# Kernel tuning notes

Measured on AMD Instinct MI355X. Metric: run time of the kernel, lower is better.

Reference implementation:

```python
import jax, jax.numpy as jnp
from jax import lax
import numpy as np


D_MODEL = 1024
BATCH = 16
SEQ = 2048
DEPTH = 1

CHUNK = 64
Q_BLOCK = 128
MLA_HEADS = 8
QK_NOPE_DIM = 64
QK_ROPE_DIM = 32
V_HEAD_DIM = 64
Q_LORA_RANK = 256
KV_LORA_RANK = 128
ATTN_WIDTH = MLA_HEADS * V_HEAD_DIM
CONV_WIDTH = D_MODEL - ATTN_WIDTH
CONV_GROUPS = 8
SHORT_CONV_K = 3
D_FF = 2816
FFN_CONV_K = 3
ROPE_THETA = 10000.0
RMS_EPS = 1e-6
LN_EPS = 1e-5
DEEPNORM_ALPHA = (2.0 * DEPTH) ** 0.25
DEEPNORM_BETA = (8.0 * DEPTH) ** -0.25
IN_PROJ_WIDTH = Q_LORA_RANK + KV_LORA_RANK + QK_ROPE_DIM + 3 * CONV_WIDTH


def layer_norm(x, g=None, b=None):
    xf = x.astype(jnp.float32)
    mu = jnp.mean(xf, axis=-1, keepdims=True)
    var = jnp.mean(jnp.square(xf - mu), axis=-1, keepdims=True)
    y = (xf - mu) * lax.rsqrt(var + LN_EPS)
    if g is not None:
        y = y * g.astype(jnp.float32) + b.astype(jnp.float32)
    return y.astype(x.dtype)


def rms_norm(x, g):
    xf = x.astype(jnp.float32)
    y = xf * lax.rsqrt(jnp.mean(jnp.square(xf), axis=-1, keepdims=True) + RMS_EPS)
    return (y * g.astype(jnp.float32)).astype(x.dtype)


def group_rms_norm(y, n_groups, g):
    B, S, W = y.shape
    yf = y.reshape(B, S, n_groups, W // n_groups).astype(jnp.float32)
    yf = yf * lax.rsqrt(jnp.mean(jnp.square(yf), axis=-1, keepdims=True) + RMS_EPS)
    return (yf.reshape(B, S, W) * g.astype(jnp.float32)).astype(y.dtype)


def rope_cos_sin(positions, dim, dtype):
    inv_freq = ROPE_THETA ** (-jnp.arange(0, dim, 2, dtype=jnp.float32) / dim)
    ang = positions.astype(jnp.float32)[..., None] * inv_freq
    return jnp.cos(ang).astype(dtype), jnp.sin(ang).astype(dtype)


def apply_rope(x, cos, sin):
    x1, x2 = jnp.split(x, 2, axis=-1)
    return jnp.concatenate([x1 * cos - x2 * sin, x2 * cos + x1 * sin], axis=-1)


def causal_dwconv(u, w, b):
    K = w.shape[0]
    S = u.shape[1]
    up = jnp.pad(u, ((0, 0), (K - 1, 0), (0, 0)))
    y = b
    for k in range(K):
        y = y + w[k] * up[:, k:k + S]
    return y


def chunk_causal_mla_attention(q_nope, q_rope, k_nope, k_rope, v):
    B, S, H, _ = q_nope.shape
    nb = S // Q_BLOCK
    scale = (QK_NOPE_DIM + QK_ROPE_DIM) ** -0.5
    key_chunk = jnp.arange(S) // CHUNK

    def to_blocks(t):
        return t.reshape((B, nb, Q_BLOCK) + t.shape[2:]).swapaxes(0, 1)

    def block(args):
        qn, qr, bi = args
        s = (jnp.einsum('bqhd,bkhd->bhqk', qn, k_nope)
             + jnp.einsum('bqhr,bkr->bhqk', qr, k_rope)).astype(jnp.float32) * scale
        q_chunk = (bi * Q_BLOCK + jnp.arange(Q_BLOCK)) // CHUNK
        allowed = key_chunk[None, :] <= q_chunk[:, None]
        s = jnp.where(allowed[None, None], s, -1e30)
        p = jax.nn.softmax(s, axis=-1).astype(v.dtype)
        return jnp.einsum('bhqk,bkhd->bqhd', p, v)

    out = lax.map(block, (to_blocks(q_nope), to_blocks(q_rope), jnp.arange(nb)))
    return out.swapaxes(0, 1).reshape(B, S, H * V_HEAD_DIM)


def hybrid_mixer(h, cos, sin, w_in, q_norm_g, w_q_up, kv_norm_g, w_kv_up,
                 conv_w, conv_b, out_norm_g, w_out):
    B, S, _ = h.shape
    proj = h @ w_in
    splits = np.cumsum([Q_LORA_RANK, KV_LORA_RANK, QK_ROPE_DIM, CONV_WIDTH, CONV_WIDTH]).tolist()
    c_q, c_kv, k_rope_raw, gate_b, gate_c, conv_v = jnp.split(proj, splits, axis=-1)

    q = (rms_norm(c_q, q_norm_g) @ w_q_up).reshape(B, S, MLA_HEADS, QK_NOPE_DIM + QK_ROPE_DIM)
    q_nope, q_rope = q[..., :QK_NOPE_DIM], q[..., QK_NOPE_DIM:]
    q_rope = apply_rope(q_rope, cos[:, :, None, :], sin[:, :, None, :])
    kv = (rms_norm(c_kv, kv_norm_g) @ w_kv_up).reshape(B, S, MLA_HEADS, QK_NOPE_DIM + V_HEAD_DIM)
    k_nope, v = kv[..., :QK_NOPE_DIM], kv[..., QK_NOPE_DIM:]
    k_rope = apply_rope(k_rope_raw, cos, sin)
    y_attn = chunk_causal_mla_attention(q_nope, q_rope, k_nope, k_rope, v)

    y_conv = gate_b * causal_dwconv(gate_c * conv_v, conv_w, conv_b)

    y = jnp.concatenate([group_rms_norm(y_attn, MLA_HEADS, out_norm_g[:ATTN_WIDTH]),
                         group_rms_norm(y_conv, CONV_GROUPS, out_norm_g[ATTN_WIDTH:])], axis=-1)
    return y @ w_out


def conv_ffn(h, w_up, ffn_conv_w, ffn_conv_b, w_down):
    u = causal_dwconv(h @ w_up, ffn_conv_w, ffn_conv_b)
    g, val = jnp.split(u, 2, axis=-1)
    return (jax.nn.silu(g) * val) @ w_down


def setup_inputs(seed: int = 0) -> dict:
    key = jax.random.key(seed)
    ks = jax.random.split(key, 24)
    L, D = DEPTH, D_MODEL

    def nrm(k, shape, scale):
        return jax.random.normal(k, shape, jnp.float32) * scale

    def gain(k, shape):
        return 1.0 + 0.02 * jax.random.normal(k, shape, jnp.float32)

    offsets = jax.random.randint(ks[2], (BATCH,), 0, 4096, dtype=jnp.int32)
    positions = offsets[:, None] + jnp.arange(SEQ, dtype=jnp.int32)[None, :]
    return {
        'x': nrm(ks[0], (BATCH, SEQ, D), 1.0),
        'c': nrm(ks[1], (BATCH, D), 1.0),
        'positions': positions,
        'w_ada': nrm(ks[3], (L, D, 6 * D), D ** -0.5),
        'b_ada': nrm(ks[4], (L, 6 * D), 0.02),
        'w_in': nrm(ks[5], (L, D, IN_PROJ_WIDTH), D ** -0.5),
        'q_norm_g': gain(ks[6], (L, Q_LORA_RANK)),
        'w_q_up': nrm(ks[7], (L, Q_LORA_RANK, MLA_HEADS * (QK_NOPE_DIM + QK_ROPE_DIM)), Q_LORA_RANK ** -0.5),
        'kv_norm_g': gain(ks[8], (L, KV_LORA_RANK)),
        'w_kv_up': nrm(ks[9], (L, KV_LORA_RANK, MLA_HEADS * (QK_NOPE_DIM + V_HEAD_DIM)), KV_LORA_RANK ** -0.5),
        'conv_w': nrm(ks[10], (L, SHORT_CONV_K, CONV_WIDTH), SHORT_CONV_K ** -0.5),
        'conv_b': nrm(ks[11], (L, CONV_WIDTH), 0.02),
        'out_norm_g': gain(ks[12], (L, D)),
        'w_out': nrm(ks[13], (L, D, D), D ** -0.5 * DEEPNORM_BETA),
        'ln1_g': gain(ks[14], (L, D)),
        'ln1_b': nrm(ks[15], (L, D), 0.02),
        'w_up': nrm(ks[16], (L, D, 2 * D_FF), D ** -0.5),
        'ffn_conv_w': nrm(ks[17], (L, FFN_CONV_K, 2 * D_FF), FFN_CONV_K ** -0.5),
        'ffn_conv_b': nrm(ks[18], (L, 2 * D_FF), 0.02),
        'w_down': nrm(ks[19], (L, D_FF, D), D_FF ** -0.5 * DEEPNORM_BETA),
        'ln2_g': gain(ks[20], (L, D)),
        'ln2_b': nrm(ks[21], (L, D), 0.02),
    }


def reference(x, c, positions, w_ada, b_ada, w_in, q_norm_g, w_q_up, kv_norm_g, w_kv_up,
              conv_w, conv_b, out_norm_g, w_out, ln1_g, ln1_b, w_up, ffn_conv_w, ffn_conv_b,
              w_down, ln2_g, ln2_b):
    cos, sin = rope_cos_sin(positions, QK_ROPE_DIM, x.dtype)
    c_act = jax.nn.silu(c)
    for l in range(DEPTH):
        mod = c_act @ w_ada[l] + b_ada[l]
        shift_m, scale_m, gate_m, shift_f, scale_f, gate_f = [m[:, None, :] for m in jnp.split(mod, 6, axis=-1)]
        h = layer_norm(x) * (1.0 + scale_m) + shift_m
        mix = hybrid_mixer(h, cos, sin, w_in[l], q_norm_g[l], w_q_up[l], kv_norm_g[l], w_kv_up[l],
                           conv_w[l], conv_b[l], out_norm_g[l], w_out[l])
        x = layer_norm(DEEPNORM_ALPHA * x + gate_m * mix, ln1_g[l], ln1_b[l])
        h = layer_norm(x) * (1.0 + scale_f) + shift_f
        ff = conv_ffn(h, w_up[l], ffn_conv_w[l], ffn_conv_b[l], w_down[l])
        x = layer_norm(DEEPNORM_ALPHA * x + gate_f * ff, ln2_g[l], ln2_b[l])
    return x
```

## Files before the change

kernel.hip:

```cpp
#include <hip/hip_runtime.h>
#include <cstdio>
#include <cstdint>

#define LAS __attribute__((address_space(3)))
#define GAS __attribute__((address_space(1)))
typedef unsigned short bf16_t;
typedef short bf16x8 __attribute__((ext_vector_type(8)));
typedef short s16x4 __attribute__((ext_vector_type(4)));
typedef float f32x4 __attribute__((ext_vector_type(4)));
typedef float f32x2 __attribute__((ext_vector_type(2)));
typedef float f32x16 __attribute__((ext_vector_type(16)));
typedef unsigned u32x4 __attribute__((ext_vector_type(4)));
typedef unsigned u32x2 __attribute__((ext_vector_type(2)));
typedef GAS unsigned gu32;

#ifndef MK_N_LAUNCHES
#define MK_N_LAUNCHES 1
#endif

constexpr int D = 1024, NB = 16, SEQ = 2048, T = NB * SEQ, NH = 8, DFF = 2816, UPW = 2 * DFF;
constexpr int PW = 1024;
constexpr int G1N = 2048;
constexpr int QW = 768, INW = 1952;
constexpr float ALPHA = 1.189207115002721f;
constexpr float QSCALE = 0.10206207261596575f * 1.4426950408889634f;
constexpr float LOG2E = 1.4426950408889634f;

constexpr size_t MiB = 1u << 20;
constexpr size_t WS_CTL = 0, CTL_ZERO_BYTES = 64 * 1024;
constexpr size_t WS_MOD = 1 * MiB;
constexpr size_t WS_ROPE = 2 * MiB;
constexpr size_t WS_SSQQ = 6 * MiB;
constexpr size_t WS_SSQKV = 6 * MiB + 512 * 1024;
constexpr size_t WS_WIN = 8 * MiB;
constexpr size_t WS_WQ = 12 * MiB;
constexpr size_t WS_WKV = 12 * MiB + 512 * 1024;
constexpr size_t WS_WOUT = 13 * MiB;
constexpr size_t WS_WUP = 15 * MiB;
constexpr size_t WS_WDN = 26 * MiB;
constexpr size_t WS_HB = 32 * MiB;
constexpr size_t WS_FF = 32 * MiB;
constexpr size_t WS_P = 96 * MiB;
constexpr size_t WS_U = 160 * MiB;
constexpr size_t WS_MIX = 96 * MiB;
constexpr size_t WS_Q = 224 * MiB;
constexpr size_t WS_KN = 272 * MiB;
constexpr size_t WS_KR = 304 * MiB;
constexpr size_t WS_V = 306 * MiB;
constexpr size_t WS_Y = 338 * MiB;
constexpr size_t WS_X1 = 338 * MiB;
constexpr size_t WS_ACT = 96 * MiB;
constexpr size_t WS_E = 272 * MiB;
constexpr size_t WS_END = 402 * MiB;
constexpr int CW_BAR = 1024;

constexpr int RING_BYTES = 131072, LDSCTL_OFF = RING_BYTES, MISC_OFF = LDSCTL_OFF + 320, LDS_BYTES = 147456;

__device__ __forceinline__ unsigned cvt_pk_bf16(float lo, float hi) { unsigned r; asm volatile("v_cvt_pk_bf16_f32 %0, %1, %2" : "=v"(r) : "v"(lo), "v"(hi)); return r; }
__device__ __forceinline__ float bf_lo(unsigned u) { return __uint_as_float(u << 16); }
__device__ __forceinline__ float bf_hi(unsigned u) { return __uint_as_float(u & 0xffff0000u); }
__device__ __forceinline__ float fexp2(float x) { return __builtin_amdgcn_exp2f(x); }
__device__ __forceinline__ float frcp(float x) { return __builtin_amdgcn_rcpf(x); }
__device__ __forceinline__ float silu_f(float v) { return v * frcp(1.f + fexp2(-LOG2E * v)); }
__device__ __forceinline__ float wave_sum(float v) {
#pragma unroll
    for (int o = 1; o < 64; o <<= 1) v += __shfl_xor(v, o);
    return v;
}

namespace pg8 {
constexpr int BM = 256, BK = 64, HALF = 128, HTB = HALF * BK * 2, STAGE_BYTES = 8 * HTB, NXCD = 8, WGM = 8;
__host__ __device__ __forceinline__ int lds_byte(int r, int c) { const int st = (r >> 4) * 2 + (c >> 5), rr = r & 15, cc = c & 31, ob = rr * 64 + cc * 2; return st * 1024 + (ob ^ (((ob >> 9) & 1) << 5)); }
__host__ __device__ __forceinline__ void stage_rc(int b, int& R, int& C) { const int st = b / 1024, sb = b % 1024, swz = sb ^ (((sb >> 9) & 1) << 5); R = (st >> 1) * 16 + swz / 64; C = (st & 1) * 32 + (swz % 64) / 2; }
__host__ __device__ __forceinline__ int perm32(int rho) { const int n = rho >> 4, i = rho & 15; return 8 * (i >> 2) + 4 * n + (i & 3); }

struct Unit { int pm, pn; };
struct Gemm { const bf16_t* A; int lda; const bf16_t* Bt; int M, N, K; };

struct StaticOrder {
    int nM, nN, nwg, G, c;
    __device__ __forceinline__ void init(int M, int N, int G_, int c_) { nM = M / BM; nN = N / BM; nwg = nM * nN; G = G_; c = c_; }
    __device__ __forceinline__ bool next(int i, Unit& u) const {
        const long L = (long)i * G + c; if (L >= nwg) return false;
        int wgid = (int)L; { const int q = nwg / NXCD, r = nwg % NXCD, xcd = wgid % NXCD, off = wgid / NXCD; wgid = (xcd < r ? xcd * (q + 1) : r * (q + 1) + (xcd - r) * q) + off; }
        const int nig = WGM * nN, gid = wgid / nig, fm = gid * WGM, gsz = (nM - fm) < WGM ? (nM - fm) : WGM;
        u.pm = fm + ((wgid % nig) % gsz); u.pn = (wgid % nig) / gsz; return true;
    }
};

template <class Epi, bool ALIGN_EPI>
__device__ __forceinline__ void gemm_phase(LAS unsigned char* lds, const Gemm g, const StaticOrder& S, const Epi& E) {
    int tid = threadIdx.x; asm volatile("" : "+v"(tid));
    const int wid = __builtin_amdgcn_readfirstlane(tid >> 6), lane = tid & 63, wr = wid >> 2, wc = wid & 3, fr = lane & 15, fq = lane >> 4;
    const int K = g.K, nt = K / BK;
    unsigned voffA[2], voffB[2];
#pragma unroll
    for (int i = 0; i < 2; ++i) { int R, C; stage_rc(tid * 16 + i * 8192, R, C);
        voffA[i] = (unsigned)(R * g.lda + C) * 2u; voffB[i] = (unsigned)(R * K + C) * 2u; }
    const size_t kstep = (size_t)(BK * 2);
    const size_t hstepA = (size_t)HALF * g.lda * 2, hstepB = (size_t)HALF * K * 2;
    const size_t tstepA = 2 * hstepA, tstepB = 2 * hstepB;
    const unsigned ldsw = (unsigned)wid * 1024u;
    const int aoff = lds_byte(wr * 64 + fr, fq * 8), boff = lds_byte(wc * 32 + fr, fq * 8);
#define PG8_SA(b, h) (((b) * 2 + (h)) * HTB)
#define PG8_SB(b, h) ((4 + (b) * 2 + (h)) * HTB)
#define PG8_STAGE(bufoff, gbase, voff) do { _Pragma("unroll") for (int _i = 0; _i < 2; ++_i) \
        __builtin_amdgcn_global_load_lds((const unsigned*)((const char*)(gbase) + (voff)[_i]), (LAS unsigned*)(lds + (bufoff) + ldsw + _i * 8192), 16, 0, 0); } while (0)
#define PG8_LDA(dst, b, h) do { _Pragma("unroll") for (int m = 0; m < 4; ++m) _Pragma("unroll") for (int k = 0; k < 2; ++k) dst[m][k] = *(const LAS bf16x8*)(lds + PG8_SA(b, h) + aoff + m * 2048 + k * 1024); } while (0)
#define PG8_LDB(dst, b, h) do { _Pragma("unroll") for (int n = 0; n < 2; ++n) _Pragma("unroll") for (int k = 0; k < 2; ++k) dst[n][k] = *(const LAS bf16x8*)(lds + PG8_SB(b, h) + boff + n * 2048 + k * 1024); } while (0)
#define PG8_MMA(ai, bj, At, Bt) do { __builtin_amdgcn_s_setprio(1); _Pragma("unroll") for (int m = 0; m < 4; ++m) _Pragma("unroll") for (int n = 0; n < 2; ++n) _Pragma("unroll") for (int k = 0; k < 2; ++k) \
        acc[ai][bj][m][n] = __builtin_amdgcn_mfma_f32_16x16x32_bf16(Bt[n][k], At[m][k], acc[ai][bj][m][n], 0, 0, 0); __builtin_amdgcn_s_setprio(0); } while (0)
#define PG8_WAIT_V(n) asm volatile("s_waitcnt vmcnt(" #n ")" ::: "memory")
#define PG8_WAIT_L(n) asm volatile("s_waitcnt lgkmcnt(" #n ")" ::: "memory")
#define PG8_BAR __builtin_amdgcn_s_barrier()
#define PG8_SCHED __builtin_amdgcn_sched_barrier(0)
    Unit cur, nxt; int ui = 0;
    if (!S.next(0, cur)) return;
    f32x4 acc[2][2][4][2];
#pragma unroll
    for (int a = 0; a < 2; ++a)
#pragma unroll
        for (int b = 0; b < 2; ++b)
#pragma unroll
            for (int m = 0; m < 4; ++m)
#pragma unroll
                for (int n = 0; n < 2; ++n) acc[a][b][m][n] = (f32x4){0.f, 0.f, 0.f, 0.f};
    bf16x8 At[4][2], B0[2][2], B1[2][2];
    const char* cA = (const char*)g.A + (size_t)cur.pm * tstepA; const char* cB = (const char*)g.Bt + (size_t)cur.pn * tstepB;
    if constexpr (Epi::HAS_PREFETCH) E.prefetch(cur, 0, lds, wid, lane);
    PG8_STAGE(PG8_SB(0, 0), cB, voffB); PG8_STAGE(PG8_SB(0, 1), cB + hstepB, voffB); PG8_STAGE(PG8_SA(0, 0), cA, voffA); PG8_STAGE(PG8_SA(0, 1), cA + hstepA, voffA);
    if (wr == 1) PG8_BAR;
    PG8_WAIT_V(2); PG8_BAR;
    PG8_STAGE(PG8_SB(1, 0), cB + kstep, voffB); PG8_STAGE(PG8_SA(1, 0), cA + kstep, voffA); PG8_STAGE(PG8_SB(1, 1), cB + hstepB + kstep, voffB);
    PG8_WAIT_V(6); PG8_BAR;
    for (;;) {
        const bool has_next = S.next(ui + 1, nxt);
        const char* nA = has_next ? (const char*)g.A + (size_t)nxt.pm * tstepA : cA; const char* nB = has_next ? (const char*)g.Bt + (size_t)nxt.pn * tstepB : cB;
#pragma nounroll
        for (int t = 0; t < nt; t += 2) {
            const bool last = (t == nt - 2);
            const char* a1 = cA + (size_t)(t + 1) * kstep;
            const char* a2 = last ? nA : cA + (size_t)(t + 2) * kstep; const char* b2 = last ? nB : cB + (size_t)(t + 2) * kstep;
            const char* a3 = a2 + kstep; const char* b3 = b2 + kstep;
            PG8_LDB(B0, 0, 0); PG8_LDB(B1, 0, 1); PG8_SCHED; PG8_LDA(At, 0, 0); PG8_STAGE(PG8_SA(1, 1), a1 + hstepA, voffA);
            PG8_WAIT_V(8); PG8_WAIT_L(0); PG8_BAR; PG8_MMA(0, 0, At, B0); PG8_MMA(0, 1, At, B1); PG8_BAR; PG8_SCHED;
            PG8_LDA(At, 0, 1); PG8_STAGE(PG8_SB(0, 0), b2, voffB); PG8_STAGE(PG8_SB(0, 1), b2 + hstepB, voffB); PG8_STAGE(PG8_SA(0, 0), a2, voffA);
            PG8_WAIT_V(8); PG8_WAIT_L(0); PG8_BAR; PG8_MMA(1, 0, At, B0); PG8_MMA(1, 1, At, B1); PG8_BAR; PG8_SCHED;
            PG8_LDB(B0, 1, 0); PG8_LDB(B1, 1, 1); PG8_SCHED; PG8_LDA(At, 1, 0); PG8_STAGE(PG8_SA(0, 1), a2 + hstepA, voffA);
            PG8_WAIT_V(8); PG8_WAIT_L(0); PG8_BAR; PG8_MMA(0, 0, At, B0); PG8_MMA(0, 1, At, B1); PG8_BAR; PG8_SCHED;
            PG8_LDA(At, 1, 1); PG8_STAGE(PG8_SB(1, 0), b3, voffB); PG8_STAGE(PG8_SB(1, 1), b3 + hstepB, voffB); PG8_STAGE(PG8_SA(1, 0), a3, voffA);
            PG8_WAIT_V(8); PG8_WAIT_L(0); PG8_BAR; PG8_MMA(1, 0, At, B0); PG8_MMA(1, 1, At, B1); PG8_BAR; PG8_SCHED;
        }
        if constexpr (ALIGN_EPI) { if (wr == 0) PG8_BAR; }
        { int t_e = threadIdx.x; asm volatile("" : "+v"(t_e)); const int fr_e = t_e & 15, fq_e = (t_e >> 4) & 3;
          if constexpr (Epi::HAS_PREFETCH) { if (has_next) E.prefetch(nxt, (ui + 1) & 1, lds, wid, t_e & 63); E.run(acc, cur, wr, wc, fr_e, fq_e, lds, ui & 1); }
          else E(acc, cur, wr, wc, fr_e, fq_e); }
        if (!has_next) break;
#pragma unroll
        for (int a = 0; a < 2; ++a)
#pragma unroll
            for (int b = 0; b < 2; ++b)
#pragma unroll
                for (int m = 0; m < 4; ++m)
#pragma unroll
                    for (int n = 0; n < 2; ++n) acc[a][b][m][n] = (f32x4){0.f, 0.f, 0.f, 0.f};
        cur = nxt; cA = nA; cB = nB; ++ui;
        if constexpr (ALIGN_EPI) { if (wr == 1) PG8_BAR; }
    }
    PG8_WAIT_V(0);
    if constexpr (!ALIGN_EPI) { if (wr == 0) PG8_BAR; }
    PG8_BAR;
#undef PG8_SA
#undef PG8_SB
#undef PG8_STAGE
#undef PG8_LDA
#undef PG8_LDB
#undef PG8_MMA
#undef PG8_WAIT_V
#undef PG8_WAIT_L
#undef PG8_BAR
#undef PG8_SCHED
}

typedef f32x4 Acc[2][2][4][2];

struct EpiStore { static constexpr bool HAS_PREFETCH = false;
    bf16_t* O; int ldc;
    __device__ __forceinline__ void operator()(const Acc& acc, const Unit& u, int wr, int wc, int fr, int fq) const {
        const int row0 = u.pm * BM + wr * 64 + fr, col0 = u.pn * BM + wc * 32 + 8 * fq;
#pragma unroll
        for (int ai = 0; ai < 2; ++ai)
#pragma unroll
            for (int m = 0; m < 4; ++m) { bf16_t* rowp = O + (size_t)(row0 + ai * HALF + m * 16) * ldc + col0;
#pragma unroll
                for (int bj = 0; bj < 2; ++bj) { const f32x4 v0 = acc[ai][bj][m][0], v1 = acc[ai][bj][m][1];
                    u32x4 w; w.x = cvt_pk_bf16(v0[0], v0[1]); w.y = cvt_pk_bf16(v0[2], v0[3]); w.z = cvt_pk_bf16(v1[0], v1[1]); w.w = cvt_pk_bf16(v1[2], v1[3]);
                    *(u32x4*)(rowp + bj * HALF) = w; } }
    }
};

struct EpiP { static constexpr bool HAS_PREFETCH = false, AFTER_DRAIN = false;
    bf16_t* O; bf16_t* U; float* ssq_q; float* ssq_kv;
    __device__ __forceinline__ void operator()(const Acc& acc, const Unit& u, int wr, int wc, int fr, int fq) const {
        const int row0 = u.pm * BM + wr * 64 + fr;
        if (u.pn >= 4) {
            bf16_t* ucol = U + 128 * (u.pn - 4) + 32 * wc + 8 * fq;
#pragma unroll
            for (int ai = 0; ai < 2; ++ai)
#pragma unroll
                for (int m = 0; m < 4; ++m) { const f32x4 v0 = acc[ai][0][m][0] * acc[ai][1][m][0], v1 = acc[ai][0][m][1] * acc[ai][1][m][1];
                    u32x4 w; w.x = cvt_pk_bf16(v0[0], v0[1]); w.y = cvt_pk_bf16(v0[2], v0[3]); w.z = cvt_pk_bf16(v1[0], v1[1]); w.w = cvt_pk_bf16(v1[2], v1[3]);
                    *(u32x4*)(ucol + (size_t)(row0 + ai * HALF + m * 16) * 512) = w; }
            return;
        }
        EpiStore st{O, PW}; st(acc, u, wr, wc, fr, fq);
        if (u.pn <= 1) {
            float* dst = (u.pn == 0) ? ssq_q : ssq_kv;
#pragma unroll
            for (int ai = 0; ai < 2; ++ai)
#pragma unroll
                for (int m = 0; m < 4; ++m) { float s = 0.f;
#pragma unroll
                    for (int n = 0; n < 2; ++n) { const f32x4 a = acc[ai][0][m][n]; s += (a[0] * a[0] + a[1] * a[1]) + (a[2] * a[2] + a[3] * a[3]); }
                    if (u.pn == 0) {
#pragma unroll
                        for (int n = 0; n < 2; ++n) { const f32x4 a = acc[ai][1][m][n]; s += (a[0] * a[0] + a[1] * a[1]) + (a[2] * a[2] + a[3] * a[3]); } }
                    s += __shfl_xor(s, 16); s += __shfl_xor(s, 32);
                    if (fq == 0) dst[(size_t)(row0 + ai * HALF + m * 16) * 4 + wc] = s; }
        }
    }
};

struct EpiQ { static constexpr bool HAS_PREFETCH = false, AFTER_DRAIN = false;
    bf16_t* Q; const float* ssq; const float* rope;
    __device__ __forceinline__ void operator()(const Acc& acc, const Unit& u, int wr, int wc, int fr, int fq) const {
        const int row0 = u.pm * BM + wr * 64 + fr;
        float f[2][4];
        { f32x4 sp[2][4];
#pragma unroll
          for (int ai = 0; ai < 2; ++ai)
#pragma unroll
              for (int m = 0; m < 4; ++m) sp[ai][m] = *(const f32x4*)(ssq + (size_t)(row0 + ai * HALF + m * 16) * 4);
#pragma unroll
          for (int ai = 0; ai < 2; ++ai)
#pragma unroll
              for (int m = 0; m < 4; ++m) f[ai][m] = rsqrtf(((sp[ai][m][0] + sp[ai][m][1]) + (sp[ai][m][2] + sp[ai][m][3])) * (1.f / 256.f) + 1e-6f) * QSCALE; }
#pragma unroll
        for (int bj = 0; bj < 2; ++bj) { const int g = 8 * u.pn + 4 * bj + wc; const bool is_rope = (g % 3) == 2;
            bf16_t* qcol = Q + 32 * g;
            if (!is_rope) {
#pragma unroll
                for (int ai = 0; ai < 2; ++ai)
#pragma unroll
                    for (int m = 0; m < 4; ++m) { const int t = row0 + ai * HALF + m * 16;
                        const f32x4 v0 = acc[ai][bj][m][0] * f[ai][m], v1 = acc[ai][bj][m][1] * f[ai][m];
                        u32x4 w; w.x = cvt_pk_bf16(v0[0], v0[1]); w.y = cvt_pk_bf16(v0[2], v0[3]); w.z = cvt_pk_bf16(v1[0], v1[1]); w.w = cvt_pk_bf16(v1[2], v1[3]);
                        *(u32x4*)(qcol + (size_t)t * QW + 8 * fq) = w; }
            } else {
#pragma unroll
                for (int ai = 0; ai < 2; ++ai) { f32x4 cs[4], sn[4];
#pragma unroll
                    for (int m = 0; m < 4; ++m) { const int t = row0 + ai * HALF + m * 16; cs[m] = *(const f32x4*)(rope + (size_t)t * 32 + 4 * fq); sn[m] = *(const f32x4*)(rope + (size_t)t * 32 + 16 + 4 * fq); }
#pragma unroll
                    for (int m = 0; m < 4; ++m) { const int t = row0 + ai * HALF + m * 16;
                        const f32x4 a0 = acc[ai][bj][m][0], a1 = acc[ai][bj][m][1];
                        const f32x4 o1 = (a0 * cs[m] - a1 * sn[m]) * f[ai][m], o2 = (a1 * cs[m] + a0 * sn[m]) * f[ai][m];
                        u32x2 w1, w2; w1.x = cvt_pk_bf16(o1[0], o1[1]); w1.y = cvt_pk_bf16(o1[2], o1[3]); w2.x = cvt_pk_bf16(o2[0], o2[1]); w2.y = cvt_pk_bf16(o2[2], o2[3]);
                        *(u32x2*)(qcol + (size_t)t * QW + 4 * fq) = w1; *(u32x2*)(qcol + (size_t)t * QW + 16 + 4 * fq) = w2; }
                    asm volatile("" ::: "memory"); }
            } }
    }
};

struct EpiKV { static constexpr bool HAS_PREFETCH = false, AFTER_DRAIN = false;
    bf16_t* KN; bf16_t* V; const float* ssq;
    __device__ __forceinline__ void operator()(const Acc& acc, const Unit& u, int wr, int wc, int fr, int fq) const {
        const int row0 = u.pm * BM + wr * 64 + fr; const int b = u.pm >> 3;
        float f[2][4];
        { f32x4 sp[2][4];
#pragma unroll
          for (int ai = 0; ai < 2; ++ai)
#pragma unroll
              for (int m = 0; m < 4; ++m) sp[ai][m] = *(const f32x4*)(ssq + (size_t)(row0 + ai * HALF + m * 16) * 4);
#pragma unroll
          for (int ai = 0; ai < 2; ++ai)
#pragma unroll
              for (int m = 0; m < 4; ++m) f[ai][m] = rsqrtf(((sp[ai][m][0] + sp[ai][m][1]) + (sp[ai][m][2] + sp[ai][m][3])) * (1.f / 128.f) + 1e-6f); }
#pragma unroll
        for (int bj = 0; bj < 2; ++bj) { const int g = 8 * u.pn + 4 * bj + wc, head = g >> 2, part = g & 3;
            char* base = (part < 2) ? (char*)KN + (4 * part + fq) * 1024 + fr * 16 : (char*)V + (part - 2) * 4096 + fr * 64 + fq * 16;
            const int mstep = (part < 2) ? 256 : 1024;
            base += (size_t)(b * 8 + head) * 32 * 8192;
#pragma unroll
            for (int ai = 0; ai < 2; ++ai) { const int tile = (4 * u.pm + 2 * ai + wr) & 31;
#pragma unroll
                for (int m = 0; m < 4; ++m) {
                    const f32x4 v0 = acc[ai][bj][m][0] * f[ai][m], v1 = acc[ai][bj][m][1] * f[ai][m];
                    u32x4 w; w.x = cvt_pk_bf16(v0[0], v0[1]); w.y = cvt_pk_bf16(v0[2], v0[3]); w.z = cvt_pk_bf16(v1[0], v1[1]); w.w = cvt_pk_bf16(v1[2], v1[3]);
                    *(u32x4*)(base + (size_t)tile * 8192 + m * mstep) = w; } } }
    }
};

template <int CTRL> __device__ __forceinline__ float dppf(float v) { return __builtin_bit_cast(float, __builtin_amdgcn_update_dpp(0, __builtin_bit_cast(int, v), CTRL, 0xf, 0xf, true)); }
template <int CTRL> __device__ __forceinline__ f32x4 dpp4(f32x4 v) { f32x4 r; r[0] = dppf<CTRL>(v[0]); r[1] = dppf<CTRL>(v[1]); r[2] = dppf<CTRL>(v[2]); r[3] = dppf<CTRL>(v[3]); return r; }

constexpr int CW_LDS = RING_BYTES + 1024;
struct EpiUp { static constexpr bool HAS_PREFETCH = true;
    bf16_t* ACT; float* E; const float* cw; const float* cb;
    __device__ __forceinline__ void prefetch(const Unit& u, int buf, LAS unsigned char* lds, int wid, int lane) const {
        if (wid < 4) { const float* base = (wid < 3) ? cw + (size_t)wid * UPW : cb;
            const float* src = base + 128 * u.pn + ((lane & 32) ? DFF : 0) + 4 * (lane & 31);
            __builtin_amdgcn_global_load_lds((const unsigned*)src, (LAS unsigned*)(lds + CW_LDS + buf * 4096 + wid * 1024), 16, 0, 0); }
    }
    __device__ __forceinline__ void run(const Acc& acc, const Unit& u, int wr, int wc, int fr, int fq, LAS unsigned char* lds, int buf) const {
        const int cl = 32 * wc + 8 * fq;
        const int cbase = 128 * u.pn + cl;
        const LAS float* wl = (const LAS float*)(lds + CW_LDS + buf * 4096) + cl;
        u32x2 res0[2][4];
#pragma unroll
        for (int n = 0; n < 2; ++n) { const int c0 = cbase + 4 * n;
            const f32x4 wg0 = *(const LAS f32x4*)(wl + 4 * n), wg1 = *(const LAS f32x4*)(wl + 256 + 4 * n), wg2 = *(const LAS f32x4*)(wl + 512 + 4 * n), bg = *(const LAS f32x4*)(wl + 768 + 4 * n);
            const f32x4 wv0 = *(const LAS f32x4*)(wl + 128 + 4 * n), wv1 = *(const LAS f32x4*)(wl + 384 + 4 * n), wv2 = *(const LAS f32x4*)(wl + 640 + 4 * n), bv = *(const LAS f32x4*)(wl + 896 + 4 * n);
#pragma unroll
            for (int ai = 0; ai < 2; ++ai) { f32x4 pg1 = {0.f, 0.f, 0.f, 0.f}, pg2 = pg1, pv1 = pg1, pv2 = pg1;
                const int blk = 4 * u.pm + 2 * ai + wr;
#pragma unroll
                for (int m = 0; m < 4; ++m) { const f32x4 gcur = acc[ai][0][m][n], vcur = acc[ai][1][m][n];
                    const f32x4 rg1 = dpp4<0x121>(gcur), rg2 = dpp4<0x122>(gcur), rv1 = dpp4<0x121>(vcur), rv2 = dpp4<0x122>(vcur);
                    const f32x4 g1 = (fr >= 1) ? rg1 : pg1, g2 = (fr >= 2) ? rg2 : pg2, v1 = (fr >= 1) ? rv1 : pv1, v2 = (fr >= 2) ? rv2 : pv2;
                    const f32x4 cg = bg + wg0 * g2 + wg1 * g1 + wg2 * gcur, cv = bv + wv0 * v2 + wv1 * v1 + wv2 * vcur;
                    f32x4 a; a[0] = silu_f(cg[0]) * cv[0]; a[1] = silu_f(cg[1]) * cv[1]; a[2] = silu_f(cg[2]) * cv[2]; a[3] = silu_f(cg[3]) * cv[3];
                    u32x2 w; w.x = cvt_pk_bf16(a[0], a[1]); w.y = cvt_pk_bf16(a[2], a[3]);
                    const int t = u.pm * BM + ai * HALF + wr * 64 + m * 16 + fr;
                    if (n == 0) res0[ai][m] = w;
                    else if (!(m == 0 && fr < 2)) { u32x4 o; o.x = res0[ai][m].x; o.y = res0[ai][m].y; o.z = w.x; o.w = w.y; *(u32x4*)(ACT + (size_t)t * DFF + cbase) = o; }
                    if (m == 0 && fr < 2) { float* e = E + ((size_t)blk * 4 + fr) * UPW + c0; *(f32x4*)e = gcur; *(f32x4*)(e + DFF) = vcur; }
                    if (m == 3 && fr >= 14) { float* e = E + ((size_t)blk * 4 + 2 + (fr - 14)) * UPW + c0; *(f32x4*)e = gcur; *(f32x4*)(e + DFF) = vcur; }
                    pg1 = rg1; pg2 = rg2; pv1 = rv1; pv2 = rv2; } } }
    }
};
}

namespace att {
constexpr int NSLOT = 3, K_OFF = 0, KSLOT = 12288, V_OFF = NSLOT * KSLOT, VSLOT = 8192, WS_OFF = V_OFF + NSLOT * VSLOT, OST_OFF = WS_OFF + 8 * 256, LDS_END = OST_OFF + 8 * 8192;
static_assert(LDS_END <= RING_BYTES, "attention LDS");
__device__ __forceinline__ int crow(int r, int hi) { return (r & 3) + 8 * (r >> 2) + 4 * hi; }
typedef short v4i16_t __attribute__((ext_vector_type(4)));
__device__ __forceinline__ s16x4 vtr(const LAS unsigned char* p) { return __builtin_bit_cast(s16x4, __builtin_amdgcn_ds_read_tr16_b64_v4i16((LAS v4i16_t*)p)); }
__device__ __forceinline__ void glds(const char* src, LAS unsigned char* dst) { unsigned keep; const unsigned d = (unsigned)__builtin_amdgcn_readfirstlane((int)(unsigned)(uintptr_t)dst);
    asm volatile("s_mov_b32 %0, m0\n\ts_mov_b32 m0, %2\n\ts_nop 0\n\tglobal_load_lds_dwordx4 %1, off\n\ts_mov_b32 m0, %0" : "=&s"(keep) : "v"(src), "s"(d) : "memory"); }
__device__ __forceinline__ float max3f(float a, float b, float c) { float r; asm("v_max3_f32 %0, %1, %2, %3" : "=v"(r) : "v"(a), "v"(b), "v"(c)); return r; }
__device__ __forceinline__ float max2f(float a, float b) { float r; asm("v_max_f32_e32 %0, %1, %2" : "=v"(r) : "v"(a), "v"(b)); return r; }
__device__ __forceinline__ float fadd_s(float a, float b) { float r; asm("v_add_f32_e32 %0, %1, %2" : "=v"(r) : "v"(a), "v"(b)); return r; }
constexpr float THRL = 4.0f;

struct AUnit { int b, h, qb; };
__device__ __forceinline__ bool unit_of(int k, int vcu, int G, AUnit& u) {
    const int it = vcu + (k >> 2) * G, r = k & 3; if (it >= 256) return false;
    const int grp = it >> 3, i8 = it & 7, bh = grp * 4 + r; u.b = bh >> 3; u.h = bh & 7;
    u.qb = (r == 0) ? 7 - i8 : (r == 1) ? i8 : (r == 2) ? 7 - (i8 ^ 1) : (i8 ^ 1); return true;
}
__device__ __forceinline__ void attn_phase(int vcu, int G, const bf16_t* Q, const bf16_t* KN, const bf16_t* KR, const bf16_t* V, bf16_t* Y, const float* ong, LAS unsigned char* lds) {
    int tid = threadIdx.x; asm volatile("" : "+v"(tid));
    const int lane = tid & 63, r32 = lane & 31, hi = lane >> 5; const int wid = __builtin_amdgcn_readfirstlane(tid >> 6);
    const int lo16 = wid * 1024 + lane * 16;
    LAS float* wsf = (LAS float*)(lds + WS_OFF + wid * 256);
    const int kl = hi * 1024 + r32 * 16, vl = ((lane >> 4) & 1) * 32 + (lane & 3) * 8 + (4 * hi + ((lane & 15) >> 2)) * 64;
#define ATT_ISSUE(U, tile, slot) do { const size_t bh_ = (size_t)((U).b * 8 + (U).h); \
        glds((const char*)KN + (bh_ * 32 + (tile)) * 8192 + lo16, lds + K_OFF + (slot) * KSLOT + wid * 1024); glds((const char*)V + (bh_ * 32 + (tile)) * 8192 + lo16, lds + V_OFF + (slot) * VSLOT + wid * 1024); \
        if (wid < 4) glds((const char*)KR + ((size_t)(U).b * 32 + (tile)) * 4096 + lo16, lds + K_OFF + (slot) * KSLOT + 8192 + wid * 1024); } while (0)
#define ATT_QLOAD(dst, U) do { const bf16_t* qp_ = Q + (size_t)((U).b * SEQ + 256 * (U).qb + 32 * wid + r32) * QW + 96 * (U).h + 8 * hi; \
        _Pragma("unroll") for (int ks = 0; ks < 6; ++ks) dst[ks] = *(const bf16x8*)(qp_ + 16 * ks); } while (0)
    AUnit cur, nxt;
    if (!unit_of(0, vcu, G, cur)) return;
    bf16x8 qr[6], qn[6];
    ATT_QLOAD(qr, cur);
    asm volatile("" : "+v"(qr[0]), "+v"(qr[1]), "+v"(qr[2]), "+v"(qr[3]), "+v"(qr[4]), "+v"(qr[5]));
    ATT_ISSUE(cur, 0, 0); ATT_ISSUE(cur, 1, 1);
    int slot = 0;
    for (int k = 0;; ++k) {
        const bool has_next = unit_of(k + 1, vcu, G, nxt);
        const int NT = 4 * cur.qb + 4, jmax = 4 * cur.qb + (wid >> 1);
        float mrun = 0.f, lrun = 0.f; f32x16 o[2]; o[0] = f32x16{}; o[1] = f32x16{}; f32x16 negm = f32x16{};
        for (int j = 0; j < NT; ++j) {
            if (j == 0 && k > 0) { if (wid < 4) asm volatile("s_waitcnt vmcnt(13) lgkmcnt(0)\n\ts_barrier" ::: "memory"); else asm volatile("s_waitcnt vmcnt(12) lgkmcnt(0)\n\ts_barrier" ::: "memory"); }
            else if (j + 1 < NT || has_next) { if (wid < 4) asm volatile("s_waitcnt vmcnt(3) lgkmcnt(0)\n\ts_barrier" ::: "memory"); else asm volatile("s_waitcnt vmcnt(2) lgkmcnt(0)\n\ts_barrier" ::: "memory"); }
            else asm volatile("s_waitcnt vmcnt(0) lgkmcnt(0)\n\ts_barrier" ::: "memory");
            { const int s2 = (slot == 0) ? 2 : slot - 1;
              if (j + 2 < NT) ATT_ISSUE(cur, j + 2, s2); else if (has_next) ATT_ISSUE(nxt, j + 2 - NT, s2); }
            if (j == NT - 1 && has_next) ATT_QLOAD(qn, nxt);
            if (j <= jmax) {
                const LAS unsigned char* kp = lds + K_OFF + slot * KSLOT + kl;
                f32x16 p0, p1;
#pragma unroll
                for (int ks = 0; ks < 6; ++ks) { const bf16x8 k0 = *(const LAS bf16x8*)(kp + ks * 2048), k1 = *(const LAS bf16x8*)(kp + ks * 2048 + 512);
                    if (ks == 0) { p0 = __builtin_amdgcn_mfma_f32_32x32x16_bf16(k0, qr[0], negm, 0, 0, 0); p1 = __builtin_amdgcn_mfma_f32_32x32x16_bf16(k1, qr[0], negm, 0, 0, 0); }
                    else { p0 = __builtin_amdgcn_mfma_f32_32x32x16_bf16(k0, qr[ks], p0, 0, 0, 0); p1 = __builtin_amdgcn_mfma_f32_32x32x16_bf16(k1, qr[ks], p1, 0, 0, 0); } }
                float rm;
                { float a = max3f(p0[0], p0[1], p1[0]), c = max3f(p0[2], p0[3], p1[1]); a = max3f(a, p1[2], p1[3]);
#pragma unroll
                  for (int r = 4; r < 16; r += 4) { a = max3f(a, p0[r], p0[r + 1]); c = max3f(c, p0[r + 2], p0[r + 3]); a = max3f(a, p1[r], p1[r + 1]); c = max3f(c, p1[r + 2], p1[r + 3]); }
                  rm = max2f(a, c); rm = max2f(rm, __shfl_xor(rm, 32)); }
                if (j == 0 || __any(rm > THRL)) {
                    const float dl = (j == 0) ? rm : fmaxf(rm, 0.f);
                    mrun += dl;
#pragma unroll
                    for (int r = 0; r < 16; ++r) { p0[r] -= dl; p1[r] -= dl; }
#pragma unroll
                    for (int r = 0; r < 16; ++r) negm[r] = -mrun;
                    if (j != 0) { const float alpha = fexp2(-dl); lrun *= alpha;
                        if (hi == 0) wsf[r32] = alpha;
#pragma unroll
                        for (int r = 0; r < 16; ++r) { const float a_ = wsf[crow(r, hi)]; o[0][r] *= a_; o[1][r] *= a_; } }
                }
#pragma unroll
                for (int r = 0; r < 16; ++r) { p0[r] = fexp2(p0[r]); p1[r] = fexp2(p1[r]); }
                { float s0 = fadd_s(p0[0], p1[0]), s1 = fadd_s(p0[1], p1[1]);
#pragma unroll
                  for (int r = 2; r < 16; r += 2) { s0 = fadd_s(s0, p0[r]); s1 = fadd_s(s1, p0[r + 1]); s0 = fadd_s(s0, p1[r]); s1 = fadd_s(s1, p1[r + 1]); }
                  lrun = fadd_s(lrun, fadd_s(s0, s1)); }
                bf16x8 pa[4];
                { u32x4 w0, w1, w2, w3;
                  w0.x = cvt_pk_bf16(p0[0], p0[1]); w0.y = cvt_pk_bf16(p0[2], p0[3]); w0.z = cvt_pk_bf16(p0[4], p0[5]); w0.w = cvt_pk_bf16(p0[6], p0[7]);
                  w1.x = cvt_pk_bf16(p0[8], p0[9]); w1.y = cvt_pk_bf16(p0[10], p0[11]); w1.z = cvt_pk_bf16(p0[12], p0[13]); w1.w = cvt_pk_bf16(p0[14], p0[15]);
                  w2.x = cvt_pk_bf16(p1[0], p1[1]); w2.y = cvt_pk_bf16(p1[2], p1[3]); w2.z = cvt_pk_bf16(p1[4], p1[5]); w2.w = cvt_pk_bf16(p1[6], p1[7]);
                  w3.x = cvt_pk_bf16(p1[8], p1[9]); w3.y = cvt_pk_bf16(p1[10], p1[11]); w3.z = cvt_pk_bf16(p1[12], p1[13]); w3.w = cvt_pk_bf16(p1[14], p1[15]);
                  pa[0] = __builtin_bit_cast(bf16x8, w0); pa[1] = __builtin_bit_cast(bf16x8, w1); pa[2] = __builtin_bit_cast(bf16x8, w2); pa[3] = __builtin_bit_cast(bf16x8, w3); }
                const LAS unsigned char* vp = lds + V_OFF + slot * VSLOT + vl;
#pragma unroll
                for (int d0 = 0; d0 < 2; ++d0)
#pragma unroll
                    for (int ks = 0; ks < 4; ++ks) { const s16x4 lo = vtr(vp + d0 * 4096 + ks * 1024), hh = vtr(vp + d0 * 4096 + ks * 1024 + 512);
                        const bf16x8 vf = {lo[0], lo[1], lo[2], lo[3], hh[0], hh[1], hh[2], hh[3]};
                        o[d0] = __builtin_amdgcn_mfma_f32_32x32x16_bf16(pa[ks], vf, o[d0], 0, 0, 0); }
            }
            slot = (slot == 2) ? 0 : slot + 1;
        }
        { const float lt = lrun + __shfl_xor(lrun, 32);
          if (hi == 0) wsf[r32] = frcp(lt);
          LAS float* stg = (LAS float*)(lds + OST_OFF + wid * 8192);
#pragma unroll
          for (int r = 0; r < 16; ++r) { const float inv = wsf[crow(r, hi)]; const int orow = crow(r, hi); stg[orow * 64 + r32] = o[0][r] * inv; stg[orow * 64 + 32 + r32] = o[1][r] * inv; }
          const int ch = lane & 7;
          const f32x4 ga = *(const f32x4*)(ong + 64 * cur.h + 8 * ch), gb = *(const f32x4*)(ong + 64 * cur.h + 8 * ch + 4);
          bf16_t* Yw = Y + (size_t)(cur.b * SEQ + 256 * cur.qb + 32 * wid) * D + 64 * cur.h + 8 * ch;
#pragma unroll
          for (int i = 0; i < 4; ++i) { const int row = i * 8 + (lane >> 3);
              const f32x4 va = *(const LAS f32x4*)(stg + row * 64 + 8 * ch), vb = *(const LAS f32x4*)(stg + row * 64 + 8 * ch + 4);
              float ss = (va[0] * va[0] + va[1] * va[1]) + (va[2] * va[2] + va[3] * va[3]) + (vb[0] * vb[0] + vb[1] * vb[1]) + (vb[2] * vb[2] + vb[3] * vb[3]);
              ss += pg8::dppf<0xB1>(ss); ss += pg8::dppf<0x4E>(ss); ss += pg8::dppf<0x141>(ss);
              const float rs = rsqrtf(ss * (1.f / 64.f) + 1e-6f);
              const f32x4 oa = va * rs * ga, ob = vb * rs * gb;
              u32x4 w; w.x = cvt_pk_bf16(oa[0], oa[1]); w.y = cvt_pk_bf16(oa[2], oa[3]); w.z = cvt_pk_bf16(ob[0], ob[1]); w.w = cvt_pk_bf16(ob[2], ob[3]);
              *(u32x4*)(Yw + (size_t)row * D) = w; } }
        if (!has_next) break;
        cur = nxt;
#pragma unroll
        for (int ks = 0; ks < 6; ++ks) qr[ks] = qn[ks];
    }
    asm volatile("s_waitcnt vmcnt(0) lgkmcnt(0)\n\ts_barrier" ::: "memory");
#undef ATT_ISSUE
#undef ATT_QLOAD
}
}

#define XB_TMO      128
#define XB_XCNT(j)  (256  + 64 * (j))
#define XB_XSUB(j)  (1280 + 64 * (j))
#define XB_XGEN(j)  (2304 + 64 * (j))
#define XB_TOP      3328
#define XB_TOPGEN   3392
#define XCD_BAR_WORDS 3456
#define XB_SPIN_CAP (1u << 18)
__device__ __forceinline__ unsigned xb_ld(unsigned* p)              { return __hip_atomic_load(p, __ATOMIC_RELAXED, __HIP_MEMORY_SCOPE_AGENT); }
__device__ __forceinline__ unsigned xb_add(unsigned* p, unsigned v) { return __hip_atomic_fetch_add(p, v, __ATOMIC_RELAXED, __HIP_MEMORY_SCOPE_AGENT); }
__device__ __forceinline__ unsigned xb_xcc_id() { return (unsigned)__builtin_amdgcn_s_getreg((3 << 11) | 20) & 0xFu; }
#define XB_SPIN(cond, bar) do { unsigned _sp = 0; while (cond) { __builtin_amdgcn_s_sleep(1); \
    if ((++_sp & 255u) == 0u) { if (xb_ld(&(bar)[XB_TMO])) break; if (_sp > XB_SPIN_CAP) { atomicAdd(&(bar)[XB_TMO], 1u); break; } } } } while (0)
struct XcdBarrier { unsigned* bar; unsigned x; volatile LAS unsigned* st; };
__device__ __forceinline__ XcdBarrier xcd_barrier_post(unsigned* bar, volatile LAS unsigned* st) {
    XcdBarrier b; b.bar = bar; b.x = xb_xcc_id(); b.st = st;
    if (threadIdx.x == 0) (void)xb_add(&bar[XB_XCNT(b.x)], 1u);
    return b;
}
__device__ __forceinline__ void xcd_barrier_complete(unsigned* bar, unsigned x, unsigned& nloc, unsigned& nx) {
    const unsigned G = gridDim.x * gridDim.y * gridDim.z;
    unsigned sum, cnt, mine, sp = 0u;
    for (;;) {
        sum = 0u; cnt = 0u; mine = 0u;
#pragma unroll
        for (unsigned j = 0; j < 16; ++j) { const unsigned c = xb_ld(&bar[XB_XCNT(j)]); sum += c; cnt += (c > 0u) ? 1u : 0u; mine = (j == x) ? c : mine; }
        if (sum == G) break;
        __builtin_amdgcn_s_sleep(1);
        if ((++sp & 255u) == 0u) { if (xb_ld(&bar[XB_TMO])) break; if (sp > XB_SPIN_CAP) { atomicAdd(&bar[XB_TMO], 1u); break; } }
    }
    nloc = mine > 0u ? mine : 1u; nx = cnt > 0u ? cnt : 1u;
}
__device__ __forceinline__ void xcd_barrier(const XcdBarrier& b) {
    asm volatile("s_waitcnt vmcnt(0)" ::: "memory");
    __syncthreads();
    if (threadIdx.x == 0) {
        unsigned* bar = b.bar;
        __builtin_amdgcn_s_waitcnt(0);
        unsigned nloc = b.st[0], nx = b.st[1];
        if (nloc == 0u) { xcd_barrier_complete(bar, b.x, nloc, nx); b.st[0] = nloc; b.st[1] = nx; }
        const unsigned old = xb_add(&bar[XB_XSUB(b.x)], 1u);
        const unsigned gen = old / nloc;
        if (old + 1u == (gen + 1u) * nloc) {
            __builtin_amdgcn_fence(__ATOMIC_RELEASE, "agent");
            asm volatile("s_waitcnt vmcnt(0)" ::: "memory");
            const unsigned og = xb_add(&bar[XB_TOP], 1u);
            const unsigned tg = og / nx;
            if (og + 1u == (tg + 1u) * nx) xb_add(&bar[XB_TOPGEN], 1u);
            else XB_SPIN(xb_ld(&bar[XB_TOPGEN]) == tg, bar);
            __builtin_amdgcn_fence(__ATOMIC_ACQUIRE, "agent");
            xb_add(&bar[XB_XGEN(b.x)], 1u);
            asm volatile("s_waitcnt vmcnt(0)" ::: "memory");
        } else {
            XB_SPIN(xb_ld(&bar[XB_XGEN(b.x)]) == gen, bar);
            __builtin_amdgcn_fence(__ATOMIC_ACQUIRE, "agent");
            asm volatile("s_waitcnt vmcnt(0)" ::: "memory");
        }
    }
    __syncthreads();
}

struct Args { const float* in[22]; const int* pos; float* out; unsigned char* ws; int ph_lo, ph_hi; };
__constant__ float c_invfreq[16] = {1.0f, 0.5623413251903491f, 0.31622776601683794f, 0.1778279410038923f, 0.1f, 0.05623413251903491f, 0.03162277660168379f, 0.01778279410038923f,
                                    0.01f, 0.005623413251903491f, 0.0031622776601683794f, 0.001778279410038923f, 0.001f, 0.0005623413251903491f, 0.00031622776601683794f, 0.0001778279410038923f};

__device__ __forceinline__ int colmap(int which, int s) {
    const int p = (s & ~31) + pg8::perm32(s & 31);
    switch (which) {
        case 0: { if (s < 1024) return p < 416 ? p : (p < 512 ? -1 : p - 96);
                  const int bj = (s >> 7) & 1, ch = 128 * ((s >> 8) - 4) + 32 * ((s >> 5) & 3) + pg8::perm32(s & 31); return (bj ? 1440 : 928) + ch; }
        case 1: return ((s >> 5) % 3 == 2) ? s : p;
        case 4: { const int pn = s >> 8, bj = (s >> 7) & 1, wc = (s >> 5) & 3; return bj * DFF + 128 * pn + 32 * wc + pg8::perm32(s & 31); }
        default: return p;
    }
}
__device__ __forceinline__ void p0_transpose_item(const float* W, int ldw, int Ksrc, const float* kscale, bf16_t* WT, int Kdst, int which, LAS float* scr, int item, int nblk, int lane) {
    const int kb = item / nblk, nb = item % nblk, k0 = 64 * kb, s0 = 32 * nb;
    const int cm = colmap(which, s0 + (lane & 31));
    float tv[32];
#pragma unroll
    for (int i = 0; i < 32; ++i) { const int k = k0 + 2 * i + (lane >> 5); tv[i] = (cm >= 0 && k < Ksrc) ? W[(size_t)k * ldw + cm] : 0.f; }
    if (kscale) {
#pragma unroll
        for (int i = 0; i < 32; ++i) { const int k = k0 + 2 * i + (lane >> 5); if (k < Ksrc) tv[i] *= kscale[k]; } }
#pragma unroll
    for (int i = 0; i < 32; ++i) scr[(2 * i + (lane >> 5)) * 33 + (lane & 31)] = tv[i];
    asm volatile("s_waitcnt lgkmcnt(0)" ::: "memory");
    const int c = lane & 7;
#pragma unroll
    for (int j = 0; j < 4; ++j) { const int n = (lane >> 3) + 8 * j; const LAS float* s = scr + (8 * c) * 33 + n;
        u32x4 o; o.x = cvt_pk_bf16(s[0 * 33], s[1 * 33]); o.y = cvt_pk_bf16(s[2 * 33], s[3 * 33]); o.z = cvt_pk_bf16(s[4 * 33], s[5 * 33]); o.w = cvt_pk_bf16(s[6 * 33], s[7 * 33]);
        *(u32x4*)(WT + (size_t)(s0 + n) * Kdst + k0 + 8 * c) = o; }
    asm volatile("s_waitcnt lgkmcnt(0)" ::: "memory");
}

constexpr int N_PHASES = 11;
#define OPAQUE_LANE(name) int name##_t = (int)threadIdx.x; asm volatile("" : "+v"(name##_t)); const int name = name##_t & 63

__global__ void __launch_bounds__(512, 2) mk_fwd(Args args) {
    extern __shared__ __attribute__((aligned(16))) unsigned char lds_raw[];
    LAS unsigned char* lds = (LAS unsigned char*)lds_raw;
    volatile LAS unsigned* MISC = (volatile LAS unsigned*)(lds + MISC_OFF);
    const int tid = threadIdx.x, lane = tid & 63, wave = __builtin_amdgcn_readfirstlane(tid >> 6);
    const int G = gridDim.x; const int bx = blockIdx.x; const int vcu = (G % 8 == 0) ? (bx % 8) * (G / 8) + bx / 8 : bx;
    const int gw = vcu * 8 + wave, NGW = G * 8;
    unsigned char* ws = args.ws;
    const float* x = args.in[0]; const float* cvec = args.in[1]; const int* pos = args.pos;
    const float* w_ada = args.in[3]; const float* b_ada = args.in[4]; const float* w_in = args.in[5];
    const float* qg = args.in[6]; const float* w_qup = args.in[7]; const float* kvg = args.in[8]; const float* w_kvup = args.in[9];
    const float* conv_w = args.in[10]; const float* conv_b = args.in[11]; const float* ong = args.in[12]; const float* w_out = args.in[13];
    const float* ln1g = args.in[14]; const float* ln1b = args.in[15]; const float* w_up = args.in[16];
    const float* fcw = args.in[17]; const float* fcb = args.in[18]; const float* w_down = args.in[19];
    const float* ln2g = args.in[20]; const float* ln2b = args.in[21];
    float* out = args.out;
    float* MOD = (float*)(ws + WS_MOD); float* ROPE = (float*)(ws + WS_ROPE); float* SSQQ = (float*)(ws + WS_SSQQ); float* SSQKV = (float*)(ws + WS_SSQKV);
    bf16_t* WIN = (bf16_t*)(ws + WS_WIN); bf16_t* WQ = (bf16_t*)(ws + WS_WQ); bf16_t* WKV = (bf16_t*)(ws + WS_WKV); bf16_t* WOUT = (bf16_t*)(ws + WS_WOUT);
    bf16_t* WUP = (bf16_t*)(ws + WS_WUP); bf16_t* WDN = (bf16_t*)(ws + WS_WDN);
    bf16_t* HB = (bf16_t*)(ws + WS_HB); bf16_t* FF = (bf16_t*)(ws + WS_FF); bf16_t* P = (bf16_t*)(ws + WS_P); bf16_t* MIX = (bf16_t*)(ws + WS_MIX);
    bf16_t* U = (bf16_t*)(ws + WS_U); bf16_t* Qb = (bf16_t*)(ws + WS_Q); bf16_t* KN = (bf16_t*)(ws + WS_KN); bf16_t* KR = (bf16_t*)(ws + WS_KR); bf16_t* Vb = (bf16_t*)(ws + WS_V);
    bf16_t* Y = (bf16_t*)(ws + WS_Y); bf16_t* X1 = (bf16_t*)(ws + WS_X1); bf16_t* ACT = (bf16_t*)(ws + WS_ACT); float* E = (float*)(ws + WS_E);

    for (int u = tid; u < (LDS_BYTES - LDSCTL_OFF) / 4; u += 512) ((LAS unsigned*)(lds + LDSCTL_OFF))[u] = 0u;
    __syncthreads();
    XcdBarrier bar; bar.bar = (unsigned*)(ws + WS_CTL) + CW_BAR; bar.x = 0; bar.st = nullptr;
    if (MK_N_LAUNCHES == 1) bar = xcd_barrier_post((unsigned*)(ws + WS_CTL) + CW_BAR, MISC + 8);
    const int lo = args.ph_lo, hi = args.ph_hi;
#ifndef PH_MASK
#define PH_MASK 0x7ff
#endif
#define IN(k) (((PH_MASK >> (k)) & 1) && lo <= (k) && (k) < hi)
#define SEAM(k) do { if (IN(k) && IN((k) + 1)) xcd_barrier(bar); } while (0)

    if (IN(0)) {
        OPAQUE_LANE(ln);
        if (bx < 192) {
            LAS float* cact = (LAS float*)lds; LAS float* part = (LAS float*)(lds + 65536);
            const int n0 = 32 * bx, c4 = tid & 7, kr = tid >> 3;
            f32x4 wv[16];
#pragma unroll
            for (int i = 0; i < 16; ++i) wv[i] = *(const f32x4*)(w_ada + (size_t)(kr + 64 * i) * 6144 + n0 + 4 * c4);
            for (int i = tid; i < 16 * 1024; i += 512) { const float v = cvec[i]; cact[i] = v * frcp(1.f + fexp2(-LOG2E * v)); }
            __syncthreads();
            f32x4 a[16];
#pragma unroll
            for (int b = 0; b < 16; ++b) a[b] = (f32x4){0.f, 0.f, 0.f, 0.f};
#pragma unroll
            for (int i = 0; i < 16; ++i) { const int k = kr + 64 * i;
#pragma unroll
                for (int b = 0; b < 16; ++b) a[b] += wv[i] * cact[b * 1024 + k];
                if ((i & 1) == 1) asm volatile("" ::: "memory"); }
#pragma unroll
            for (int b = 0; b < 16; ++b)
#pragma unroll
                for (int e = 0; e < 4; ++e) { float v = a[b][e]; v += __shfl_xor(v, 8); v += __shfl_xor(v, 16); v += __shfl_xor(v, 32); a[b][e] = v; }
            if (ln < 8) {
#pragma unroll
                for (int b = 0; b < 16; ++b) *(LAS f32x4*)(part + (wave * 16 + b) * 32 + 4 * c4) = a[b]; }
            __syncthreads();
            { const int b = tid >> 5, col = tid & 31; float s = 0.f;
#pragma unroll
              for (int w8 = 0; w8 < 8; ++w8) s += part[(w8 * 16 + b) * 32 + col];
              MOD[b * 6144 + n0 + col] = s + b_ada[n0 + col]; }
            __syncthreads();
        }
        for (int idx = gw * 64 + ln; idx < T * 16; idx += NGW * 64) { const int t = idx >> 4, i = idx & 15; const float ang = (float)pos[t] * c_invfreq[i];
            ROPE[(size_t)t * 32 + i] = cosf(ang); ROPE[(size_t)t * 32 + 16 + i] = sinf(ang); }
    }
    SEAM(0);
    if (IN(1)) {
        OPAQUE_LANE(ln);
        {
        LAS float* scr = (LAS float*)(lds + wave * 16384);
        constexpr int I0 = 16 * 64, I1 = 4 * 24, I2 = 4 * 32, I3 = 16 * 32, I4 = 16 * 176, I5 = 44 * 32, NIT = I0 + I1 + I2 + I3 + I4 + I5;
        for (int it = gw; it < NIT; it += NGW) {
            int r = it;
            if (r < I0) { p0_transpose_item(w_in, INW, D, nullptr, WIN, D, 0, scr, r, 64, ln); continue; } r -= I0;
            if (r < I1) { p0_transpose_item(w_qup, QW, 256, qg, WQ, 256, 1, scr, r, 24, ln); continue; } r -= I1;
            if (r < I2) { p0_transpose_item(w_kvup, 1024, 128, kvg, WKV, 256, 2, scr, r, 32, ln); continue; } r -= I2;
            if (r < I3) { p0_transpose_item(w_out, D, D, nullptr, WOUT, D, 3, scr, r, 32, ln); continue; } r -= I3;
            if (r < I4) { p0_transpose_item(w_up, UPW, D, nullptr, WUP, D, 4, scr, r, 176, ln); continue; } r -= I4;
            p0_transpose_item(w_down, D, DFF, nullptr, WDN, DFF, 5, scr, r, 32, ln);
        }
            }
        for (int row0 = gw * 16; row0 < T; row0 += NGW * 16) { const int b = row0 / SEQ; const float* mb = MOD + b * 6144;
            f32x4 sc[4], sh[4];
#pragma unroll
            for (int j = 0; j < 4; ++j) { const int col = 4 * ln + 256 * j; sh[j] = *(const f32x4*)(mb + col); sc[j] = *(const f32x4*)(mb + 1024 + col) + 1.f; }
            for (int rr = 0; rr < 16; ++rr) { const int t = row0 + rr; const float* xr = x + (size_t)t * D;
                f32x4 v[4]; float s = 0.f;
#pragma unroll
                for (int j = 0; j < 4; ++j) { v[j] = *(const f32x4*)(xr + 4 * ln + 256 * j); s += (v[j][0] + v[j][1]) + (v[j][2] + v[j][3]); }
                const float mean = wave_sum(s) * (1.f / D); float q = 0.f;
#pragma unroll
                for (int j = 0; j < 4; ++j) { v[j] = v[j] - mean; q += (v[j][0] * v[j][0] + v[j][1] * v[j][1]) + (v[j][2] * v[j][2] + v[j][3] * v[j][3]); }
                const float rstd = rsqrtf(wave_sum(q) * (1.f / D) + 1e-5f);
#pragma unroll
                for (int j = 0; j < 4; ++j) { const f32x4 o = v[j] * rstd * sc[j] + sh[j]; u32x2 w; w.x = cvt_pk_bf16(o[0], o[1]); w.y = cvt_pk_bf16(o[2], o[3]);
                    *(u32x2*)(HB + (size_t)t * D + 4 * ln + 256 * j) = w; } } }
    }
    SEAM(1);
    if (IN(2)) {
        pg8::Gemm g{HB, D, WIN, T, G1N, D}; pg8::StaticOrder S; S.init(T, G1N, G, bx);
        pg8::EpiP E1{P, U, SSQQ, SSQKV};
        pg8::gemm_phase<pg8::EpiP, true>(lds, g, S, E1);
    }
    SEAM(2);
    if (IN(3)) {
        OPAQUE_LANE(ln);
#ifndef P3_MASK
#define P3_MASK 15
#endif
        if (P3_MASK & 1) { pg8::Gemm g{P, PW, WQ, T, QW, 256}; pg8::StaticOrder S; S.init(T, QW, G, bx); pg8::EpiQ E2{Qb, SSQQ, ROPE}; pg8::gemm_phase<pg8::EpiQ, true>(lds, g, S, E2); }
        if (P3_MASK & 2) { pg8::Gemm g{P + 256, PW, WKV, T, 1024, 256}; pg8::StaticOrder S; S.init(T, 1024, G, bx); pg8::EpiKV E3{KN, Vb, SSQKV}; pg8::gemm_phase<pg8::EpiKV, true>(lds, g, S, E3); }
        if (P3_MASK & 4) for (int row0 = gw * 16; row0 < T; row0 += NGW * 16) {
            { const int t = row0 + (ln >> 2), c = ln & 3, i0 = 8 * (c & 1); const bf16_t* pr = P + (size_t)t * PW + 384;
              const u32x4 r1 = *(const u32x4*)(pr + i0), r2 = *(const u32x4*)(pr + 16 + i0);
              const f32x4 ca = *(const f32x4*)(ROPE + (size_t)t * 32 + i0), cb = *(const f32x4*)(ROPE + (size_t)t * 32 + i0 + 4), sa = *(const f32x4*)(ROPE + (size_t)t * 32 + 16 + i0), sb = *(const f32x4*)(ROPE + (size_t)t * 32 + 16 + i0 + 4);
              float ov[8];
#pragma unroll
              for (int e = 0; e < 8; ++e) { const float x1 = (e & 1) ? bf_hi(r1[e >> 1]) : bf_lo(r1[e >> 1]), x2 = (e & 1) ? bf_hi(r2[e >> 1]) : bf_lo(r2[e >> 1]);
                  const float cs = (e < 4) ? ca[e & 3] : cb[e & 3], sn = (e < 4) ? sa[e & 3] : sb[e & 3];
                  ov[e] = (c < 2) ? x1 * cs - x2 * sn : x2 * cs + x1 * sn; }
              u32x4 o; o.x = cvt_pk_bf16(ov[0], ov[1]); o.y = cvt_pk_bf16(ov[2], ov[3]); o.z = cvt_pk_bf16(ov[4], ov[5]); o.w = cvt_pk_bf16(ov[6], ov[7]);
              *(u32x4*)((char*)KR + (size_t)(t >> 6) * 4096 + c * 1024 + (t & 63) * 16) = o; }
            const int c0 = 8 * ln;
            float w0[8], w1[8], w2[8], cb8[8], gn[8];
#pragma unroll
            for (int e = 0; e < 8; ++e) { w0[e] = conv_w[c0 + e]; w1[e] = conv_w[512 + c0 + e]; w2[e] = conv_w[1024 + c0 + e]; cb8[e] = conv_b[c0 + e]; gn[e] = ong[512 + c0 + e]; }
            float um2[8], um1[8];
#pragma unroll
            for (int e = 0; e < 8; ++e) { um2[e] = 0.f; um1[e] = 0.f; }
            if ((row0 % SEQ) != 0) {
                const u32x4 a2 = *(const u32x4*)(U + (size_t)(row0 - 2) * 512 + c0), a1 = *(const u32x4*)(U + (size_t)(row0 - 1) * 512 + c0);
#pragma unroll
                for (int e = 0; e < 4; ++e) { um2[2 * e] = bf_lo(a2[e]); um2[2 * e + 1] = bf_hi(a2[e]); um1[2 * e] = bf_lo(a1[e]); um1[2 * e + 1] = bf_hi(a1[e]); }
            }
            for (int rr = 0; rr < 16; ++rr) { const int t = row0 + rr;
                const u32x4 gb = *(const u32x4*)(P + (size_t)t * PW + 512 + c0), uu = *(const u32x4*)(U + (size_t)t * 512 + c0);
                float u0[8], yv[8]; float ss = 0.f;
#pragma unroll
                for (int e = 0; e < 4; ++e) { u0[2 * e] = bf_lo(uu[e]); u0[2 * e + 1] = bf_hi(uu[e]); }
#pragma unroll
                for (int e = 0; e < 8; ++e) { const float gbe = (e & 1) ? bf_hi(gb[e >> 1]) : bf_lo(gb[e >> 1]);
                    yv[e] = gbe * (cb8[e] + w0[e] * um2[e] + w1[e] * um1[e] + w2[e] * u0[e]); ss += yv[e] * yv[e]; um2[e] = um1[e]; um1[e] = u0[e]; }
                ss += __shfl_xor(ss, 1); ss += __shfl_xor(ss, 2); ss += __shfl_xor(ss, 4);
                const float rs = rsqrtf(ss * (1.f / 64.f) + 1e-6f);
                u32x4 o; o.x = cvt_pk_bf16(yv[0] * rs * gn[0], yv[1] * rs * gn[1]); o.y = cvt_pk_bf16(yv[2] * rs * gn[2], yv[3] * rs * gn[3]);
                o.z = cvt_pk_bf16(yv[4] * rs * gn[4], yv[5] * rs * gn[5]); o.w = cvt_pk_bf16(yv[6] * rs * gn[6], yv[7] * rs * gn[7]);
                *(u32x4*)(Y + (size_t)t * D + 512 + c0) = o; }
        }
    }
    SEAM(3);
    if (IN(4)) {
        att::attn_phase(vcu, G, Qb, KN, KR, Vb, Y, ong, lds);
    }
    SEAM(4);
    if (IN(5)) {
        pg8::Gemm g{Y, D, WOUT, T, D, D}; pg8::StaticOrder S; S.init(T, D, G, bx); pg8::EpiStore E4{MIX, D};
        pg8::gemm_phase<pg8::EpiStore, true>(lds, g, S, E4);
    }
    SEAM(5);
    if (IN(6)) {
        OPAQUE_LANE(ln);
        for (int row0 = gw * 16; row0 < T; row0 += NGW * 16) { const int b = row0 / SEQ; const float* mb = MOD + b * 6144;
            f32x4 gt[4], g1v[4], b1v[4], sc[4], sh[4];
#pragma unroll
            for (int j = 0; j < 4; ++j) { const int col = 4 * ln + 256 * j; gt[j] = *(const f32x4*)(mb + 2048 + col); g1v[j] = *(const f32x4*)(ln1g + col); b1v[j] = *(const f32x4*)(ln1b + col);
                sh[j] = *(const f32x4*)(mb + 3072 + col); sc[j] = *(const f32x4*)(mb + 4096 + col) + 1.f; }
            for (int rr = 0; rr < 16; ++rr) { const int t = row0 + rr;
                f32x4 v[4]; float s = 0.f;
#pragma unroll
                for (int j = 0; j < 4; ++j) { const int col = 4 * ln + 256 * j; const f32x4 xv = *(const f32x4*)(x + (size_t)t * D + col); const u32x2 mw = *(const u32x2*)(MIX + (size_t)t * D + col);
                    const f32x4 mx = {bf_lo(mw.x), bf_hi(mw.x), bf_lo(mw.y), bf_hi(mw.y)};
                    v[j] = xv * ALPHA + gt[j] * mx; s += (v[j][0] + v[j][1]) + (v[j][2] + v[j][3]); }
                float mean = wave_sum(s) * (1.f / D); float q = 0.f;
#pragma unroll
                for (int j = 0; j < 4; ++j) { v[j] = v[j] - mean; q += (v[j][0] * v[j][0] + v[j][1] * v[j][1]) + (v[j][2] * v[j][2] + v[j][3] * v[j][3]); }
                float rstd = rsqrtf(wave_sum(q) * (1.f / D) + 1e-5f);
                s = 0.f;
#pragma unroll
                for (int j = 0; j < 4; ++j) { v[j] = v[j] * rstd * g1v[j] + b1v[j]; u32x2 w; w.x = cvt_pk_bf16(v[j][0], v[j][1]); w.y = cvt_pk_bf16(v[j][2], v[j][3]); *(u32x2*)(X1 + (size_t)t * D + 4 * ln + 256 * j) = w; s += (v[j][0] + v[j][1]) + (v[j][2] + v[j][3]); }
                mean = wave_sum(s) * (1.f / D); q = 0.f;
#pragma unroll
                for (int j = 0; j < 4; ++j) { v[j] = v[j] - mean; q += (v[j][0] * v[j][0] + v[j][1] * v[j][1]) + (v[j][2] * v[j][2] + v[j][3] * v[j][3]); }
                rstd = rsqrtf(wave_sum(q) * (1.f / D) + 1e-5f);
#pragma unroll
                for (int j = 0; j < 4; ++j) { const f32x4 o = v[j] * rstd * sc[j] + sh[j]; u32x2 w; w.x = cvt_pk_bf16(o[0], o[1]); w.y = cvt_pk_bf16(o[2], o[3]);
                    *(u32x2*)(HB + (size_t)t * D + 4 * ln + 256 * j) = w; } } }
    }
    SEAM(6);
    if (IN(7)) {
        pg8::Gemm g{HB, D, WUP, T, UPW, D}; pg8::StaticOrder S; S.init(T, UPW, G, bx); pg8::EpiUp E5{ACT, E, fcw, fcb};
        pg8::gemm_phase<pg8::EpiUp, true>(lds, g, S, E5);
    }
    SEAM(7);
    if (IN(8)) {
        OPAQUE_LANE(ln);
        constexpr int NITEM = 512 * 2 * (DFF / 4);
        for (int it = (gw * 64 + ln); it < NITEM; it += NGW * 64) { const int c4 = it % (DFF / 4), rb = it / (DFF / 4), rr = rb & 1, blk = rb >> 1; const int c0 = 4 * c4;
            const bool first = (blk & 31) == 0;
            const float* e0 = E + ((size_t)blk * 4 + rr) * UPW + c0;
            const float* em1 = (rr == 0) ? E + ((size_t)(blk - 1) * 4 + 3) * UPW + c0 : E + ((size_t)blk * 4 + 0) * UPW + c0;
            const float* em2 = (rr == 0) ? E + ((size_t)(blk - 1) * 4 + 2) * UPW + c0 : E + ((size_t)(blk - 1) * 4 + 3) * UPW + c0;
            const f32x4 z = {0.f, 0.f, 0.f, 0.f};
            const f32x4 g0 = *(const f32x4*)e0, v0 = *(const f32x4*)(e0 + DFF);
            const bool has1 = !(first && rr == 0), has2 = !first;
            const f32x4 g1 = has1 ? *(const f32x4*)em1 : z, v1 = has1 ? *(const f32x4*)(em1 + DFF) : z;
            const f32x4 g2 = has2 ? *(const f32x4*)em2 : z, v2 = has2 ? *(const f32x4*)(em2 + DFF) : z;
            const f32x4 wg0 = *(const f32x4*)(fcw + c0), wg1 = *(const f32x4*)(fcw + UPW + c0), wg2 = *(const f32x4*)(fcw + 2 * UPW + c0), bg = *(const f32x4*)(fcb + c0);
            const f32x4 wv0 = *(const f32x4*)(fcw + DFF + c0), wv1 = *(const f32x4*)(fcw + UPW + DFF + c0), wv2 = *(const f32x4*)(fcw + 2 * UPW + DFF + c0), bv = *(const f32x4*)(fcb + DFF + c0);
            const f32x4 cg = bg + wg0 * g2 + wg1 * g1 + wg2 * g0, cv = bv + wv0 * v2 + wv1 * v1 + wv2 * v0;
            u32x2 w; w.x = cvt_pk_bf16(silu_f(cg[0]) * cv[0], silu_f(cg[1]) * cv[1]); w.y = cvt_pk_bf16(silu_f(cg[2]) * cv[2], silu_f(cg[3]) * cv[3]);
            *(u32x2*)(ACT + (size_t)(64 * blk + rr) * DFF + c0) = w; }
    }
    SEAM(8);
    if (IN(9)) {
        pg8::Gemm g{ACT, DFF, WDN, T, D, DFF}; pg8::StaticOrder S; S.init(T, D, G, bx); pg8::EpiStore E6{FF, D};
        pg8::gemm_phase<pg8::EpiStore, true>(lds, g, S, E6);
    }
    SEAM(9);
    if (IN(10)) {
        OPAQUE_LANE(ln);
        for (int row0 = gw * 16; row0 < T; row0 += NGW * 16) { const int b = row0 / SEQ; const float* mb = MOD + b * 6144;
            f32x4 gt[4], g2v[4], b2v[4];
#pragma unroll
            for (int j = 0; j < 4; ++j) { const int col = 4 * ln + 256 * j; gt[j] = *(const f32x4*)(mb + 5120 + col); g2v[j] = *(const f32x4*)(ln2g + col); b2v[j] = *(const f32x4*)(ln2b + col); }
            for (int rr = 0; rr < 16; ++rr) { const int t = row0 + rr;
                f32x4 v[4]; float s = 0.f;
#pragma unroll
                for (int j = 0; j < 4; ++j) { const int col = 4 * ln + 256 * j; const u32x2 xw = *(const u32x2*)(X1 + (size_t)t * D + col); const f32x4 xv = {bf_lo(xw.x), bf_hi(xw.x), bf_lo(xw.y), bf_hi(xw.y)}; const u32x2 mw = *(const u32x2*)(FF + (size_t)t * D + col);
                    const f32x4 mx = {bf_lo(mw.x), bf_hi(mw.x), bf_lo(mw.y), bf_hi(mw.y)};
                    v[j] = xv * ALPHA + gt[j] * mx; s += (v[j][0] + v[j][1]) + (v[j][2] + v[j][3]); }
                const float mean = wave_sum(s) * (1.f / D); float q = 0.f;
#pragma unroll
                for (int j = 0; j < 4; ++j) { v[j] = v[j] - mean; q += (v[j][0] * v[j][0] + v[j][1] * v[j][1]) + (v[j][2] * v[j][2] + v[j][3] * v[j][3]); }
                const float rstd = rsqrtf(wave_sum(q) * (1.f / D) + 1e-5f);
#pragma unroll
                for (int j = 0; j < 4; ++j) { *(f32x4*)(out + (size_t)t * D + 4 * ln + 256 * j) = v[j] * rstd * g2v[j] + b2v[j]; } } }
    }
#undef IN
#undef SEAM
}

extern "C" void kernel_launch(void* const* d_in, const int* in_sizes, int n_in, void* d_out, int out_size, void* d_ws, size_t ws_size, hipStream_t stream) {
    static int grid = 0;
    if (grid == 0) {
        if (n_in != 22 || in_sizes[0] != T * D || out_size != T * D || ws_size < WS_END) { fprintf(stderr, "kernel_launch: unexpected shapes / workspace (n_in %d, ws %zu)\n", n_in, ws_size); grid = -1; return; }
        int dev = 0, cus = 0, per_cu = 0;
        if (hipGetDevice(&dev) != hipSuccess || hipDeviceGetAttribute(&cus, hipDeviceAttributeMultiprocessorCount, dev) != hipSuccess) { grid = -1; return; }
        if (hipFuncSetAttribute((const void*)mk_fwd, hipFuncAttributeMaxDynamicSharedMemorySize, LDS_BYTES) != hipSuccess) { fprintf(stderr, "kernel_launch: hipFuncSetAttribute failed\n"); grid = -1; return; }
        if (hipOccupancyMaxActiveBlocksPerMultiprocessor(&per_cu, (const void*)mk_fwd, 512, LDS_BYTES) != hipSuccess || per_cu < 1) { fprintf(stderr, "kernel_launch: occupancy query says %d blocks per CU\n", per_cu); (void)hipGetLastError(); grid = -1; return; }
        grid = cus;
    }
    if (grid < 0) return;
    hipMemsetAsync((char*)d_ws + WS_CTL, 0, CTL_ZERO_BYTES, stream);
    Args a{};
    for (int i = 0; i < 22; ++i) a.in[i] = (const float*)d_in[i];
    a.pos = (const int*)d_in[2]; a.out = (float*)d_out; a.ws = (unsigned char*)d_ws;
#if MK_N_LAUNCHES == 1
    a.ph_lo = 0; a.ph_hi = N_PHASES;
    hipLaunchKernelGGL(mk_fwd, dim3(grid), dim3(512), LDS_BYTES, stream, a);
#else
    for (int p = 0; p < N_PHASES; ++p) { a.ph_lo = p; a.ph_hi = p + 1; hipLaunchKernelGGL(mk_fwd, dim3(grid), dim3(512), LDS_BYTES, stream, a); }
#endif
}
```

Baseline: 1.092 ms.

## Merge in-projection conv GEMM with Q/KV up-projections into one mixed-unit GEMM phase

```diff
diff --git a/kernel.hip b/kernel.hip
--- a/kernel.hip
+++ b/kernel.hip
@@ -142,10 +142,13 @@
             const char* a1 = cA + (size_t)(t + 1) * kstep;
             const char* a2 = last ? nA : cA + (size_t)(t + 2) * kstep; const char* b2 = last ? nB : cB + (size_t)(t + 2) * kstep;
             const char* a3 = a2 + kstep; const char* b3 = b2 + kstep;
+            const bool rlx = (Epi::NST > 0) && (t == 0) && (ui > 0);
             PG8_LDB(B0, 0, 0); PG8_LDB(B1, 0, 1); PG8_SCHED; PG8_LDA(At, 0, 0); PG8_STAGE(PG8_SA(1, 1), a1 + hstepA, voffA);
-            PG8_WAIT_V(8); PG8_WAIT_L(0); PG8_BAR; PG8_MMA(0, 0, At, B0); PG8_MMA(0, 1, At, B1); PG8_BAR; PG8_SCHED;
+            if (rlx) { if constexpr (Epi::NST >= 16) PG8_WAIT_V(24); else PG8_WAIT_V(16); } else PG8_WAIT_V(8);
+            PG8_WAIT_L(0); PG8_BAR; PG8_MMA(0, 0, At, B0); PG8_MMA(0, 1, At, B1); PG8_BAR; PG8_SCHED;
             PG8_LDA(At, 0, 1); PG8_STAGE(PG8_SB(0, 0), b2, voffB); PG8_STAGE(PG8_SB(0, 1), b2 + hstepB, voffB); PG8_STAGE(PG8_SA(0, 0), a2, voffA);
-            PG8_WAIT_V(8); PG8_WAIT_L(0); PG8_BAR; PG8_MMA(1, 0, At, B0); PG8_MMA(1, 1, At, B1); PG8_BAR; PG8_SCHED;
+            if (rlx) { if constexpr (Epi::NST >= 16) PG8_WAIT_V(24); else PG8_WAIT_V(16); } else PG8_WAIT_V(8);
+            PG8_WAIT_L(0); PG8_BAR; PG8_MMA(1, 0, At, B0); PG8_MMA(1, 1, At, B1); PG8_BAR; PG8_SCHED;
             PG8_LDB(B0, 1, 0); PG8_LDB(B1, 1, 1); PG8_SCHED; PG8_LDA(At, 1, 0); PG8_STAGE(PG8_SA(0, 1), a2 + hstepA, voffA);
             PG8_WAIT_V(8); PG8_WAIT_L(0); PG8_BAR; PG8_MMA(0, 0, At, B0); PG8_MMA(0, 1, At, B1); PG8_BAR; PG8_SCHED;
             PG8_LDA(At, 1, 1); PG8_STAGE(PG8_SB(1, 0), b3, voffB); PG8_STAGE(PG8_SB(1, 1), b3 + hstepB, voffB); PG8_STAGE(PG8_SA(1, 0), a3, voffA);
@@ -182,9 +185,110 @@
 #undef PG8_SCHED
 }
 
+struct MUnit { const char* A; const char* B; int nt; unsigned kb2; int type; Unit u; };
+template <class Sched, class Disp>
+__device__ __forceinline__ void gemm_multi(LAS unsigned char* lds, const Sched& S, const Disp& E) {
+    int tid = threadIdx.x; asm volatile("" : "+v"(tid));
+    const int wid = __builtin_amdgcn_readfirstlane(tid >> 6), lane = tid & 63, wr = wid >> 2, wc = wid & 3, fr = lane & 15, fq = lane >> 4;
+    unsigned voffA[2], rB[2], cB2[2];
+#pragma unroll
+    for (int i = 0; i < 2; ++i) { int R, C; stage_rc(tid * 16 + i * 8192, R, C); voffA[i] = (unsigned)(R * 1024 + C) * 2u; rB[i] = (unsigned)R; cB2[i] = (unsigned)C * 2u; }
+    const size_t kstep = (size_t)(BK * 2);
+    const size_t hstepA = (size_t)HALF * 1024 * 2;
+    const unsigned ldsw = (unsigned)wid * 1024u;
+    const int aoff = lds_byte(wr * 64 + fr, fq * 8), boff = lds_byte(wc * 32 + fr, fq * 8);
+#define PG8_SA(b, h) (((b) * 2 + (h)) * HTB)
+#define PG8_SB(b, h) ((4 + (b) * 2 + (h)) * HTB)
+#define PG8_STAGE(bufoff, gbase, voff) do { _Pragma("unroll") for (int _i = 0; _i < 2; ++_i) \
+        __builtin_amdgcn_global_load_lds((const unsigned*)((const char*)(gbase) + (voff)[_i]), (LAS unsigned*)(lds + (bufoff) + ldsw + _i * 8192), 16, 0, 0); } while (0)
+#define PG8_LDA(dst, b, h) do { _Pragma("unroll") for (int m = 0; m < 4; ++m) _Pragma("unroll") for (int k = 0; k < 2; ++k) dst[m][k] = *(const LAS bf16x8*)(lds + PG8_SA(b, h) + aoff + m * 2048 + k * 1024); } while (0)
+#define PG8_LDB(dst, b, h) do { _Pragma("unroll") for (int n = 0; n < 2; ++n) _Pragma("unroll") for (int k = 0; k < 2; ++k) dst[n][k] = *(const LAS bf16x8*)(lds + PG8_SB(b, h) + boff + n * 2048 + k * 1024); } while (0)
+#define PG8_MMA(ai, bj, At, Bt) do { __builtin_amdgcn_s_setprio(1); _Pragma("unroll") for (int m = 0; m < 4; ++m) _Pragma("unroll") for (int n = 0; n < 2; ++n) _Pragma("unroll") for (int k = 0; k < 2; ++k) \
+        acc[ai][bj][m][n] = __builtin_amdgcn_mfma_f32_16x16x32_bf16(Bt[n][k], At[m][k], acc[ai][bj][m][n], 0, 0, 0); __builtin_amdgcn_s_setprio(0); } while (0)
+#define PG8_WAIT_V(n) asm volatile("s_waitcnt vmcnt(" #n ")" ::: "memory")
+#define PG8_WAIT_L(n) asm volatile("s_waitcnt lgkmcnt(" #n ")" ::: "memory")
+#define PG8_BAR __builtin_amdgcn_s_barrier()
+#define PG8_SCHED __builtin_amdgcn_sched_barrier(0)
+    MUnit cur, nxt; int ui = 0; int relax = 0;
+    if (!S.next(0, cur)) return;
+    f32x4 acc[2][2][4][2];
+#pragma unroll
+    for (int a = 0; a < 2; ++a)
+#pragma unroll
+        for (int b = 0; b < 2; ++b)
+#pragma unroll
+            for (int m = 0; m < 4; ++m)
+#pragma unroll
+                for (int n = 0; n < 2; ++n) acc[a][b][m][n] = (f32x4){0.f, 0.f, 0.f, 0.f};
+    bf16x8 At[4][2], B0[2][2], B1[2][2];
+    const char* cA = cur.A; const char* cB = cur.B;
+    E.prefetch(cur, 0, lds, wid, lane);
+    unsigned voffB[2]; voffB[0] = rB[0] * cur.kb2 + cB2[0]; voffB[1] = rB[1] * cur.kb2 + cB2[1];
+    size_t hstepB = (size_t)HALF * cur.kb2;
+    PG8_STAGE(PG8_SB(0, 0), cB, voffB); PG8_STAGE(PG8_SB(0, 1), cB + hstepB, voffB); PG8_STAGE(PG8_SA(0, 0), cA, voffA); PG8_STAGE(PG8_SA(0, 1), cA + hstepA, voffA);
+    if (wr == 1) PG8_BAR;
+    PG8_WAIT_V(2); PG8_BAR;
+    PG8_STAGE(PG8_SB(1, 0), cB + kstep, voffB); PG8_STAGE(PG8_SA(1, 0), cA + kstep, voffA); PG8_STAGE(PG8_SB(1, 1), cB + hstepB + kstep, voffB);
+    PG8_WAIT_V(6); PG8_BAR;
+    for (;;) {
+        const bool has_next = S.next(ui + 1, nxt);
+        if (!has_next) nxt = cur;
+        const char* nA = nxt.A; const char* nB = nxt.B;
+        unsigned nvoffB[2]; nvoffB[0] = rB[0] * nxt.kb2 + cB2[0]; nvoffB[1] = rB[1] * nxt.kb2 + cB2[1];
+        const size_t nhstepB = (size_t)HALF * nxt.kb2;
+        const int nt = cur.nt;
+#pragma nounroll
+        for (int t = 0; t < nt; t += 2) {
+            const bool last = (t == nt - 2);
+            const char* a1 = cA + (size_t)(t + 1) * kstep;
+            const char* a2 = last ? nA : cA + (size_t)(t + 2) * kstep; const char* b2 = last ? nB : cB + (size_t)(t + 2) * kstep;
+            const char* a3 = a2 + kstep; const char* b3 = b2 + kstep;
+            unsigned vB2[2]; vB2[0] = last ? nvoffB[0] : voffB[0]; vB2[1] = last ? nvoffB[1] : voffB[1];
+            const size_t hB2 = last ? nhstepB : hstepB;
+            const int rlx = (t == 0) ? relax : 0;
+            PG8_LDB(B0, 0, 0); PG8_LDB(B1, 0, 1); PG8_SCHED; PG8_LDA(At, 0, 0); PG8_STAGE(PG8_SA(1, 1), a1 + hstepA, voffA);
+            if (rlx >= 16) PG8_WAIT_V(24); else if (rlx >= 8) PG8_WAIT_V(16); else PG8_WAIT_V(8);
+            PG8_WAIT_L(0); PG8_BAR; PG8_MMA(0, 0, At, B0); PG8_MMA(0, 1, At, B1); PG8_BAR; PG8_SCHED;
+            PG8_LDA(At, 0, 1); PG8_STAGE(PG8_SB(0, 0), b2, vB2); PG8_STAGE(PG8_SB(0, 1), b2 + hB2, vB2); PG8_STAGE(PG8_SA(0, 0), a2, voffA);
+            if (rlx >= 16) PG8_WAIT_V(24); else if (rlx >= 8) PG8_WAIT_V(16); else PG8_WAIT_V(8);
+            PG8_WAIT_L(0); PG8_BAR; PG8_MMA(1, 0, At, B0); PG8_MMA(1, 1, At, B1); PG8_BAR; PG8_SCHED;
+            PG8_LDB(B0, 1, 0); PG8_LDB(B1, 1, 1); PG8_SCHED; PG8_LDA(At, 1, 0); PG8_STAGE(PG8_SA(0, 1), a2 + hstepA, voffA);
+            PG8_WAIT_V(8); PG8_WAIT_L(0); PG8_BAR; PG8_MMA(0, 0, At, B0); PG8_MMA(0, 1, At, B1); PG8_BAR; PG8_SCHED;
+            PG8_LDA(At, 1, 1); PG8_STAGE(PG8_SB(1, 0), b3, vB2); PG8_STAGE(PG8_SB(1, 1), b3 + hB2, vB2); PG8_STAGE(PG8_SA(1, 0), a3, voffA);
+            PG8_WAIT_V(8); PG8_WAIT_L(0); PG8_BAR; PG8_MMA(1, 0, At, B0); PG8_MMA(1, 1, At, B1); PG8_BAR; PG8_SCHED;
+        }
+        if (wr == 0) PG8_BAR;
+        { int t_e = threadIdx.x; asm volatile("" : "+v"(t_e)); if (has_next) E.prefetch(nxt, (ui + 1) & 1, lds, wid, t_e & 63); E(acc, cur, wr, wc, t_e & 15, (t_e >> 4) & 3, lds, ui & 1); }
+        if (!has_next) break;
+#pragma unroll
+        for (int a = 0; a < 2; ++a)
+#pragma unroll
+            for (int b = 0; b < 2; ++b)
+#pragma unroll
+                for (int m = 0; m < 4; ++m)
+#pragma unroll
+                    for (int n = 0; n < 2; ++n) acc[a][b][m][n] = (f32x4){0.f, 0.f, 0.f, 0.f};
+        relax = (cur.type == 0 && cur.u.pn >= 4) ? 8 : 16;
+        cur = nxt; cA = nA; cB = nB; voffB[0] = nvoffB[0]; voffB[1] = nvoffB[1]; hstepB = nhstepB; ++ui;
+        if (wr == 1) PG8_BAR;
+    }
+    PG8_WAIT_V(0);
+    PG8_BAR;
+#undef PG8_SA
+#undef PG8_SB
+#undef PG8_STAGE
+#undef PG8_LDA
+#undef PG8_LDB
+#undef PG8_MMA
+#undef PG8_WAIT_V
+#undef PG8_WAIT_L
+#undef PG8_BAR
+#undef PG8_SCHED
+}
+
 typedef f32x4 Acc[2][2][4][2];
 
-struct EpiStore { static constexpr bool HAS_PREFETCH = false;
+struct EpiStore { static constexpr bool HAS_PREFETCH = false; static constexpr int NST = 16;
     bf16_t* O; int ldc;
     __device__ __forceinline__ void operator()(const Acc& acc, const Unit& u, int wr, int wc, int fr, int fq) const {
         const int row0 = u.pm * BM + wr * 64 + fr, col0 = u.pn * BM + wc * 32 + 8 * fq;
@@ -199,7 +303,7 @@
     }
 };
 
-struct EpiP { static constexpr bool HAS_PREFETCH = false, AFTER_DRAIN = false;
+struct EpiP { static constexpr bool HAS_PREFETCH = false, AFTER_DRAIN = false; static constexpr int NST = 8;
     bf16_t* O; bf16_t* U; float* ssq_q; float* ssq_kv;
     __device__ __forceinline__ void operator()(const Acc& acc, const Unit& u, int wr, int wc, int fr, int fq) const {
         const int row0 = u.pm * BM + wr * 64 + fr;
@@ -231,7 +335,7 @@
     }
 };
 
-struct EpiQ { static constexpr bool HAS_PREFETCH = false, AFTER_DRAIN = false;
+struct EpiQ { static constexpr bool HAS_PREFETCH = false, AFTER_DRAIN = false; static constexpr int NST = 0;
     bf16_t* Q; const float* ssq; const float* rope;
     __device__ __forceinline__ void operator()(const Acc& acc, const Unit& u, int wr, int wc, int fr, int fq) const {
         const int row0 = u.pm * BM + wr * 64 + fr;
@@ -272,20 +376,17 @@
     }
 };
 
-struct EpiKV { static constexpr bool HAS_PREFETCH = false, AFTER_DRAIN = false;
-    bf16_t* KN; bf16_t* V; const float* ssq;
-    __device__ __forceinline__ void operator()(const Acc& acc, const Unit& u, int wr, int wc, int fr, int fq) const {
-        const int row0 = u.pm * BM + wr * 64 + fr; const int b = u.pm >> 3;
+constexpr int SSQ_LDS = RING_BYTES + 1024;
+struct EpiKV { static constexpr bool HAS_PREFETCH = false, AFTER_DRAIN = false; static constexpr int NST = 16;
+    bf16_t* KN; bf16_t* V;
+    __device__ __forceinline__ void operator()(const Acc& acc, const Unit& u, int wr, int wc, int fr, int fq, LAS unsigned char* lds, int buf) const {
+        const int b = u.pm >> 3;
+        const LAS f32x4* sq = (const LAS f32x4*)(lds + SSQ_LDS + buf * 4096) + wr * 64 + fr;
         float f[2][4];
-        { f32x4 sp[2][4];
-#pragma unroll
-          for (int ai = 0; ai < 2; ++ai)
-#pragma unroll
-              for (int m = 0; m < 4; ++m) sp[ai][m] = *(const f32x4*)(ssq + (size_t)(row0 + ai * HALF + m * 16) * 4);
-#pragma unroll
-          for (int ai = 0; ai < 2; ++ai)
-#pragma unroll
-              for (int m = 0; m < 4; ++m) f[ai][m] = rsqrtf(((sp[ai][m][0] + sp[ai][m][1]) + (sp[ai][m][2] + sp[ai][m][3])) * (1.f / 128.f) + 1e-6f); }
+#pragma unroll
+        for (int ai = 0; ai < 2; ++ai)
+#pragma unroll
+            for (int m = 0; m < 4; ++m) { const f32x4 sp = sq[ai * HALF + m * 16]; f[ai][m] = rsqrtf(((sp[0] + sp[1]) + (sp[2] + sp[3])) * (1.f / 128.f) + 1e-6f); }
 #pragma unroll
         for (int bj = 0; bj < 2; ++bj) { const int g = 8 * u.pn + 4 * bj + wc, head = g >> 2, part = g & 3;
             char* base = (part < 2) ? (char*)KN + (4 * part + fq) * 1024 + fr * 16 : (char*)V + (part - 2) * 4096 + fr * 64 + fq * 16;
@@ -301,11 +402,35 @@
     }
 };
 
+struct MixedOrder {
+    const char* HB; const char* P; const char* WIN; const char* WQ; const char* WKV; int G, c;
+    __device__ __forceinline__ void set_long(int k, MUnit& m) const { const int li = k * G + c, w = (li % NXCD) * 96 + li / NXCD, pm = w / 6, pn = 2 + w % 6;
+        m.A = HB + (size_t)pm * (256 * 1024 * 2); m.B = WIN + (size_t)pn * (256 * 1024 * 2); m.nt = 16; m.kb2 = 2048u; m.type = 0; m.u.pm = pm; m.u.pn = pn; }
+    __device__ __forceinline__ void set_short(int k, MUnit& m) const { const int si = k * G + c, s = (si % NXCD) * 112 + si / NXCD;
+        if (s < 384) { const int pm = s / 3, pn = s % 3; m.A = P + (size_t)pm * (256 * 1024 * 2); m.B = WQ + (size_t)pn * (256 * 256 * 2); m.nt = 4; m.kb2 = 512u; m.type = 1; m.u.pm = pm; m.u.pn = pn; }
+        else { const int s2 = s - 384, pm = s2 >> 2, pn = s2 & 3; m.A = P + 512 + (size_t)pm * (256 * 1024 * 2); m.B = WKV + (size_t)pn * (256 * 256 * 2); m.nt = 4; m.kb2 = 512u; m.type = 2; m.u.pm = pm; m.u.pn = pn; } }
+    __device__ __forceinline__ bool next(int i, MUnit& m) const {
+        const int ns = (c < 128) ? 4 : 3; if (i >= 3 + ns) return false;
+        const int k = i >> 1; const bool even = (c & 1) == 0;
+        if (i == 6) { set_short(3, m); return true; }
+        if (even == ((i & 1) == 0)) set_long(k, m); else set_short(k, m);
+        return true;
+    }
+};
+struct EpiMix { EpiP p; EpiStore q; EpiKV kv; const float* ssqkv;
+    __device__ __forceinline__ void prefetch(const MUnit& m, int buf, LAS unsigned char* lds, int wid, int lane) const {
+        if (m.type == 2 && wid < 4) __builtin_amdgcn_global_load_lds((const unsigned*)(ssqkv + (size_t)m.u.pm * 1024 + wid * 256 + lane * 4), (LAS unsigned*)(lds + SSQ_LDS + buf * 4096 + wid * 1024), 16, 0, 0);
+    }
+    __device__ __forceinline__ void operator()(const Acc& acc, const MUnit& m, int wr, int wc, int fr, int fq, LAS unsigned char* lds, int buf) const {
+        if (m.type == 0) p(acc, m.u, wr, wc, fr, fq); else if (m.type == 1) q(acc, m.u, wr, wc, fr, fq); else kv(acc, m.u, wr, wc, fr, fq, lds, buf);
+    }
+};
+
 template <int CTRL> __device__ __forceinline__ float dppf(float v) { return __builtin_bit_cast(float, __builtin_amdgcn_update_dpp(0, __builtin_bit_cast(int, v), CTRL, 0xf, 0xf, true)); }
 template <int CTRL> __device__ __forceinline__ f32x4 dpp4(f32x4 v) { f32x4 r; r[0] = dppf<CTRL>(v[0]); r[1] = dppf<CTRL>(v[1]); r[2] = dppf<CTRL>(v[2]); r[3] = dppf<CTRL>(v[3]); return r; }
 
 constexpr int CW_LDS = RING_BYTES + 1024;
-struct EpiUp { static constexpr bool HAS_PREFETCH = true;
+struct EpiUp { static constexpr bool HAS_PREFETCH = true; static constexpr int NST = 0;
     bf16_t* ACT; float* E; const float* cw; const float* cb;
     __device__ __forceinline__ void prefetch(const Unit& u, int buf, LAS unsigned char* lds, int wid, int lane) const {
         if (wid < 4) { const float* base = (wid < 3) ? cw + (size_t)wid * UPW : cb;
@@ -360,7 +485,7 @@
     const int grp = it >> 3, i8 = it & 7, bh = grp * 4 + r; u.b = bh >> 3; u.h = bh & 7;
     u.qb = (r == 0) ? 7 - i8 : (r == 1) ? i8 : (r == 2) ? 7 - (i8 ^ 1) : (i8 ^ 1); return true;
 }
-__device__ __forceinline__ void attn_phase(int vcu, int G, const bf16_t* Q, const bf16_t* KN, const bf16_t* KR, const bf16_t* V, bf16_t* Y, const float* ong, LAS unsigned char* lds) {
+__device__ __forceinline__ void attn_phase(int vcu, int G, const float* ssqq, const float* rope, const bf16_t* Q, const bf16_t* KN, const bf16_t* KR, const bf16_t* V, bf16_t* Y, const float* ong, LAS unsigned char* lds) {
     int tid = threadIdx.x; asm volatile("" : "+v"(tid));
     const int lane = tid & 63, r32 = lane & 31, hi = lane >> 5; const int wid = __builtin_amdgcn_readfirstlane(tid >> 6);
     const int lo16 = wid * 1024 + lane * 16;
@@ -369,12 +494,23 @@
 #define ATT_ISSUE(U, tile, slot) do { const size_t bh_ = (size_t)((U).b * 8 + (U).h); \
         glds((const char*)KN + (bh_ * 32 + (tile)) * 8192 + lo16, lds + K_OFF + (slot) * KSLOT + wid * 1024); glds((const char*)V + (bh_ * 32 + (tile)) * 8192 + lo16, lds + V_OFF + (slot) * VSLOT + wid * 1024); \
         if (wid < 4) glds((const char*)KR + ((size_t)(U).b * 32 + (tile)) * 4096 + lo16, lds + K_OFF + (slot) * KSLOT + 8192 + wid * 1024); } while (0)
-#define ATT_QLOAD(dst, U) do { const bf16_t* qp_ = Q + (size_t)((U).b * SEQ + 256 * (U).qb + 32 * wid + r32) * QW + 96 * (U).h + 8 * hi; \
-        _Pragma("unroll") for (int ks = 0; ks < 6; ++ks) dst[ks] = *(const bf16x8*)(qp_ + 16 * ks); } while (0)
+#define ATT_QLOAD(dst, aux, U) do { const size_t row_ = (size_t)((U).b * SEQ + 256 * (U).qb + 32 * wid + r32); const bf16_t* qp_ = Q + row_ * QW + 96 * (U).h + 8 * hi; \
+        _Pragma("unroll") for (int ks = 0; ks < 6; ++ks) dst[ks] = *(const bf16x8*)(qp_ + 16 * ks); \
+        aux[0] = *(const f32x4*)(ssqq + row_ * 4); aux[1] = *(const f32x4*)(rope + row_ * 32 + 8 * hi); aux[2] = *(const f32x4*)(rope + row_ * 32 + 8 * hi + 4); \
+        aux[3] = *(const f32x4*)(rope + row_ * 32 + 16 + 8 * hi); aux[4] = *(const f32x4*)(rope + row_ * 32 + 16 + 8 * hi + 4); } while (0)
+#define ATT_QFIX(q, aux) do { const float f_ = rsqrtf(((aux[0][0] + aux[0][1]) + (aux[0][2] + aux[0][3])) * (1.f / 256.f) + 1e-6f) * QSCALE; \
+        _Pragma("unroll") for (int ks = 0; ks < 4; ++ks) { const u32x4 w_ = __builtin_bit_cast(u32x4, q[ks]); u32x4 o_; \
+            _Pragma("unroll") for (int e = 0; e < 4; ++e) o_[e] = cvt_pk_bf16(bf_lo(w_[e]) * f_, bf_hi(w_[e]) * f_); q[ks] = __builtin_bit_cast(bf16x8, o_); } \
+        { const u32x4 a_ = __builtin_bit_cast(u32x4, q[4]), b_ = __builtin_bit_cast(u32x4, q[5]); u32x4 oa_, ob_; \
+          _Pragma("unroll") for (int e = 0; e < 4; ++e) { const float x1l = bf_lo(a_[e]), x1h = bf_hi(a_[e]), x2l = bf_lo(b_[e]), x2h = bf_hi(b_[e]); \
+              const float cl = (e < 2) ? aux[1][2 * e] : aux[2][2 * e - 4], ch = (e < 2) ? aux[1][2 * e + 1] : aux[2][2 * e - 3], sl = (e < 2) ? aux[3][2 * e] : aux[4][2 * e - 4], sh = (e < 2) ? aux[3][2 * e + 1] : aux[4][2 * e - 3]; \
+              oa_[e] = cvt_pk_bf16((x1l * cl - x2l * sl) * f_, (x1h * ch - x2h * sh) * f_); ob_[e] = cvt_pk_bf16((x2l * cl + x1l * sl) * f_, (x2h * ch + x1h * sh) * f_); } \
+          q[4] = __builtin_bit_cast(bf16x8, oa_); q[5] = __builtin_bit_cast(bf16x8, ob_); } } while (0)
     AUnit cur, nxt;
     if (!unit_of(0, vcu, G, cur)) return;
-    bf16x8 qr[6], qn[6];
-    ATT_QLOAD(qr, cur);
+    bf16x8 qr[6], qn[6]; f32x4 qa[5], qna[5];
+    ATT_QLOAD(qr, qa, cur);
+    ATT_QFIX(qr, qa);
     asm volatile("" : "+v"(qr[0]), "+v"(qr[1]), "+v"(qr[2]), "+v"(qr[3]), "+v"(qr[4]), "+v"(qr[5]));
     ATT_ISSUE(cur, 0, 0); ATT_ISSUE(cur, 1, 1);
     int slot = 0;
@@ -388,7 +524,7 @@
             else asm volatile("s_waitcnt vmcnt(0) lgkmcnt(0)\n\ts_barrier" ::: "memory");
             { const int s2 = (slot == 0) ? 2 : slot - 1;
               if (j + 2 < NT) ATT_ISSUE(cur, j + 2, s2); else if (has_next) ATT_ISSUE(nxt, j + 2 - NT, s2); }
-            if (j == NT - 1 && has_next) ATT_QLOAD(qn, nxt);
+            if (j == NT - 1 && has_next) ATT_QLOAD(qn, qna, nxt);
             if (j <= jmax) {
                 const LAS unsigned char* kp = lds + K_OFF + slot * KSLOT + kl;
                 f32x16 p0, p1;
@@ -457,10 +593,12 @@
         cur = nxt;
 #pragma unroll
         for (int ks = 0; ks < 6; ++ks) qr[ks] = qn[ks];
+        ATT_QFIX(qr, qna);
     }
     asm volatile("s_waitcnt vmcnt(0) lgkmcnt(0)\n\ts_barrier" ::: "memory");
 #undef ATT_ISSUE
 #undef ATT_QLOAD
+#undef ATT_QFIX
 }
 }
 
@@ -534,7 +672,6 @@
     switch (which) {
         case 0: { if (s < 1024) return p < 416 ? p : (p < 512 ? -1 : p - 96);
                   const int bj = (s >> 7) & 1, ch = 128 * ((s >> 8) - 4) + 32 * ((s >> 5) & 3) + pg8::perm32(s & 31); return (bj ? 1440 : 928) + ch; }
-        case 1: return ((s >> 5) % 3 == 2) ? s : p;
         case 4: { const int pn = s >> 8, bj = (s >> 7) & 1, wc = (s >> 5) & 3; return bj * DFF + 128 * pn + 32 * wc + pg8::perm32(s & 31); }
         default: return p;
     }
@@ -665,19 +802,14 @@
     }
     SEAM(1);
     if (IN(2)) {
-        pg8::Gemm g{HB, D, WIN, T, G1N, D}; pg8::StaticOrder S; S.init(T, G1N, G, bx);
+        pg8::Gemm g{HB, D, WIN, T, 512, D}; pg8::StaticOrder S; S.init(T, 512, G, bx);
         pg8::EpiP E1{P, U, SSQQ, SSQKV};
         pg8::gemm_phase<pg8::EpiP, true>(lds, g, S, E1);
     }
     SEAM(2);
     if (IN(3)) {
         OPAQUE_LANE(ln);
-#ifndef P3_MASK
-#define P3_MASK 15
-#endif
-        if (P3_MASK & 1) { pg8::Gemm g{P, PW, WQ, T, QW, 256}; pg8::StaticOrder S; S.init(T, QW, G, bx); pg8::EpiQ E2{Qb, SSQQ, ROPE}; pg8::gemm_phase<pg8::EpiQ, true>(lds, g, S, E2); }
-        if (P3_MASK & 2) { pg8::Gemm g{P + 256, PW, WKV, T, 1024, 256}; pg8::StaticOrder S; S.init(T, 1024, G, bx); pg8::EpiKV E3{KN, Vb, SSQKV}; pg8::gemm_phase<pg8::EpiKV, true>(lds, g, S, E3); }
-        if (P3_MASK & 4) for (int row0 = gw * 16; row0 < T; row0 += NGW * 16) {
+        for (int row0 = gw * 16; row0 < T; row0 += NGW * 16) {
             { const int t = row0 + (ln >> 2), c = ln & 3, i0 = 8 * (c & 1); const bf16_t* pr = P + (size_t)t * PW + 384;
               const u32x4 r1 = *(const u32x4*)(pr + i0), r2 = *(const u32x4*)(pr + 16 + i0);
               const f32x4 ca = *(const f32x4*)(ROPE + (size_t)t * 32 + i0), cb = *(const f32x4*)(ROPE + (size_t)t * 32 + i0 + 4), sa = *(const f32x4*)(ROPE + (size_t)t * 32 + 16 + i0), sb = *(const f32x4*)(ROPE + (size_t)t * 32 + 16 + i0 + 4);
@@ -688,6 +820,16 @@
                   ov[e] = (c < 2) ? x1 * cs - x2 * sn : x2 * cs + x1 * sn; }
               u32x4 o; o.x = cvt_pk_bf16(ov[0], ov[1]); o.y = cvt_pk_bf16(ov[2], ov[3]); o.z = cvt_pk_bf16(ov[4], ov[5]); o.w = cvt_pk_bf16(ov[6], ov[7]);
               *(u32x4*)((char*)KR + (size_t)(t >> 6) * 4096 + c * 1024 + (t & 63) * 16) = o; }
+        }
+        { pg8::MixedOrder S{(const char*)HB, (const char*)P, (const char*)WIN, (const char*)WQ, (const char*)WKV, G, bx};
+          pg8::EpiMix EM{pg8::EpiP{P, U, SSQQ, SSQKV}, pg8::EpiStore{Qb, QW}, pg8::EpiKV{KN, Vb}, SSQKV};
+          pg8::gemm_multi<pg8::MixedOrder, pg8::EpiMix>(lds, S, EM); }
+    }
+    SEAM(3);
+    if (IN(4)) {
+        att::attn_phase(vcu, G, SSQQ, ROPE, Qb, KN, KR, Vb, Y, ong, lds);
+        { OPAQUE_LANE(ln);
+        for (int row0 = gw * 16; row0 < T; row0 += NGW * 16) {
             const int c0 = 8 * ln;
             float w0[8], w1[8], w2[8], cb8[8], gn[8];
 #pragma unroll
@@ -714,10 +856,7 @@
                 o.z = cvt_pk_bf16(yv[4] * rs * gn[4], yv[5] * rs * gn[5]); o.w = cvt_pk_bf16(yv[6] * rs * gn[6], yv[7] * rs * gn[7]);
                 *(u32x4*)(Y + (size_t)t * D + 512 + c0) = o; }
         }
-    }
-    SEAM(3);
-    if (IN(4)) {
-        att::attn_phase(vcu, G, Qb, KN, KR, Vb, Y, ong, lds);
+            }
     }
     SEAM(4);
     if (IN(5)) {
```

Measured after the change: 1.088 ms. Within noise of the previous version (-0.4%).
